# Optimization experiments

Measured on AMD Instinct MI355X. Metric: run time of the kernel, lower is better.

## Reference

```python
"""Hybrid decoder trunk: DEPTH layers of a macaron hybrid block whose token-mixing width is split
into two parallel head groups (Hymba style): a native-sparse-attention group (compressed /
selected / sliding-window branches with ALiBi) and an HGRN2 gated-linear-recurrence group.

Input : x (BATCH, SEQ, D_MODEL) float32 plus per-layer parameters (stacked on a leading DEPTH axis).
Output: (BATCH, SEQ, D_MODEL) float32, after a final RMSNorm.
"""
import jax, jax.numpy as jnp
from jax import lax
import numpy as np

D_MODEL = 1024
BATCH = 4
SEQ = 4096
DEPTH = 2

D_MIX = D_MODEL
EPS = 1e-6
NEG = -1e30
FORCE = 1e6
F_FLOOR = 1e-30
NSA_HEADS = 8
NSA_KV_GROUPS = 2
NSA_HD = 64
CMP_LEN = 32
CMP_STRIDE = 16
CMP_HID = 256
SEL_BLOCK = 64
SEL_TOPK = 16
SEL_QBLOCK = 32
WINDOW = 512
WIN_QBLOCK = 128
HG_HEADS = 4
HG_DK = 128
HG_DV = 128
HG_CHUNK = 64
D_FF = 2752

NSA_WIDTH = NSA_HEADS * NSA_HD
HG_WIDTH = HG_HEADS * HG_DV
KV_W = NSA_KV_GROUPS * NSA_HD
IN_SIZES = (NSA_WIDTH, KV_W, KV_W, KV_W, KV_W, KV_W, KV_W, NSA_HEADS * 3,
            HG_HEADS * HG_DK, HG_HEADS * HG_DK, HG_WIDTH, HG_WIDTH)
IN_COLS = sum(IN_SIZES)
IN_SPLITS = tuple(int(v) for v in np.cumsum(IN_SIZES)[:-1])


def rms_norm(x, g):
    xf = x.astype(jnp.float32)
    y = xf * lax.rsqrt(jnp.mean(xf * xf, axis=-1, keepdims=True) + EPS)
    return (y * g.astype(jnp.float32)).astype(x.dtype)


def swiglu(x, w_gu, w_down):
    gate, up = jnp.split(x @ w_gu, 2, axis=-1)
    return (jax.nn.silu(gate) * up) @ w_down


def alibi_slopes(n):
    return jnp.asarray([2.0 ** (-8.0 * (i + 1) / n) for i in range(n)], dtype=jnp.float32)


def compress(kv, pos_emb, w1, w2):
    B, S, G, dk = kv.shape
    chunks = kv.reshape(B, S // CMP_STRIDE, CMP_STRIDE, G, dk)
    blocks = jnp.concatenate([chunks[:, :-1], chunks[:, 1:]], axis=2) + pos_emb[:, None, :]
    nb = blocks.shape[1]
    flat = blocks.transpose(0, 1, 3, 2, 4).reshape(B, nb, G, CMP_LEN * dk)
    return jax.nn.gelu(flat @ w1) @ w2


def nsa_group(q, k_c, v_c, k_s, v_s, k_w, v_w, gate_logits,
              cmp_pos_k, cmp_pos_v, cmp_k_w1, cmp_k_w2, cmp_v_w1, cmp_v_w2):
    B, S = q.shape[:2]
    G, Hg, dk = NSA_KV_GROUPS, NSA_HEADS // NSA_KV_GROUPS, NSA_HD
    scale = dk ** -0.5
    slopes = alibi_slopes(NSA_HEADS).reshape(G, Hg)
    q5 = q.reshape(B, S, G, Hg, dk)
    kv4 = lambda t: t.reshape(B, S, G, dk)
    pos = jnp.arange(S, dtype=jnp.int32)

    kc = compress(kv4(k_c), cmp_pos_k, cmp_k_w1, cmp_k_w2)
    vc = compress(kv4(v_c), cmp_pos_v, cmp_v_w1, cmp_v_w2)
    nb = kc.shape[1]
    blk_end = jnp.arange(nb, dtype=jnp.int32) * CMP_STRIDE + (CMP_LEN - 1)
    dist_c = pos[:, None] - blk_end[None, :]
    s_c = jnp.einsum('bsgnd,bcgd->bsgnc', q5, kc).astype(jnp.float32) * scale
    s_c = s_c - slopes[:, :, None] * dist_c.astype(jnp.float32)[:, None, None, :]
    s_c = jnp.where((dist_c >= 0)[:, None, None, :], s_c, NEG)
    p_c = jax.nn.softmax(s_c, axis=-1)
    p_c = jnp.where((pos >= CMP_LEN - 1)[:, None, None, None], p_c, 0.0)
    o_cmp = jnp.einsum('bsgnc,bcgd->bsgnd', p_c.astype(vc.dtype), vc)

    imp = p_c.sum(axis=3)
    padded = jnp.pad(imp, ((0, 0), (0, 0), (0, 0), (1, 1)))
    chunk_imp = padded[..., :-1] + padded[..., 1:]
    ns = S // SEL_BLOCK
    p_slc = chunk_imp.reshape(B, S, G, ns, SEL_BLOCK // CMP_STRIDE).sum(-1)
    blk = jnp.arange(ns, dtype=jnp.int32)
    cur = pos // SEL_BLOCK
    forced = (blk[None] == 0) | (blk[None] == cur[:, None]) | (blk[None] == cur[:, None] - 1)
    causal = blk[None] * SEL_BLOCK <= pos[:, None]
    score = jnp.where(forced[:, None], FORCE, jnp.where(causal[:, None], p_slc, NEG))
    n_sel = min(SEL_TOPK, ns)
    _, sel_idx = lax.top_k(score, n_sel)

    k_blocks = kv4(k_s).reshape(B, ns, SEL_BLOCK, G, dk).transpose(0, 3, 1, 2, 4)
    v_blocks = kv4(v_s).reshape(B, ns, SEL_BLOCK, G, dk).transpose(0, 3, 1, 2, 4)
    nq = S // SEL_QBLOCK
    b_ix = jnp.arange(B)[:, None, None, None]
    g_ix = jnp.arange(G)[None, None, :, None]
    l_ar = jnp.arange(SEL_BLOCK, dtype=jnp.int32)

    def sel_step(args):
        qb, idx, qi = args
        kg = k_blocks[b_ix, g_ix, idx]
        vg = v_blocks[b_ix, g_ix, idx]
        s = jnp.einsum('btgnd,btgkld->btgnkl', qb, kg).astype(jnp.float32) * scale
        qpos = qi * SEL_QBLOCK + jnp.arange(SEL_QBLOCK, dtype=jnp.int32)
        kpos = idx[..., None] * SEL_BLOCK + l_ar
        dist = qpos[None, :, None, None, None] - kpos
        s = s - slopes[None, None, :, :, None, None] * dist.astype(jnp.float32)[:, :, :, None]
        s = jnp.where((dist >= 0)[:, :, :, None], s, NEG)
        p = jax.nn.softmax(s.reshape(s.shape[:4] + (-1,)), axis=-1).reshape(s.shape)
        return jnp.einsum('btgnkl,btgkld->btgnd', p.astype(vg.dtype), vg)

    o_sel = lax.map(sel_step, (q5.reshape(B, nq, SEL_QBLOCK, G, Hg, dk).swapaxes(0, 1),
                               sel_idx.reshape(B, nq, SEL_QBLOCK, G, n_sel).swapaxes(0, 1),
                               jnp.arange(nq, dtype=jnp.int32)))
    o_sel = o_sel.swapaxes(0, 1).reshape(B, S, G, Hg, dk)

    nwq = S // WIN_QBLOCK
    n_kb = WINDOW // WIN_QBLOCK + 1
    kw_len = n_kb * WIN_QBLOCK

    def band(t):
        tp = jnp.pad(kv4(t), ((0, 0), (WINDOW, 0), (0, 0), (0, 0)))
        tp = tp.reshape(B, nwq + WINDOW // WIN_QBLOCK, WIN_QBLOCK, G, dk)
        return jnp.concatenate([tp[:, j:j + nwq] for j in range(n_kb)], axis=2).swapaxes(0, 1)

    def win_step(args):
        qb, kb, vb, qi = args
        s = jnp.einsum('btgnd,bkgd->btgnk', qb, kb).astype(jnp.float32) * scale
        qpos = qi * WIN_QBLOCK + jnp.arange(WIN_QBLOCK, dtype=jnp.int32)
        kpos = qi * WIN_QBLOCK - WINDOW + jnp.arange(kw_len, dtype=jnp.int32)
        dist = qpos[:, None] - kpos[None, :]
        valid = (dist >= 0) & (dist < WINDOW) & (kpos >= 0)[None, :]
        s = s - slopes[None, None, :, :, None] * dist.astype(jnp.float32)[None, :, None, None, :]
        s = jnp.where(valid[None, :, None, None, :], s, NEG)
        p = jax.nn.softmax(s, axis=-1)
        return jnp.einsum('btgnk,bkgd->btgnd', p.astype(vb.dtype), vb)

    o_win = lax.map(win_step, (q5.reshape(B, nwq, WIN_QBLOCK, G, Hg, dk).swapaxes(0, 1),
                               band(k_w), band(v_w), jnp.arange(nwq, dtype=jnp.int32)))
    o_win = o_win.swapaxes(0, 1).reshape(B, S, G, Hg, dk)

    g = jax.nn.sigmoid(gate_logits.astype(jnp.float32)).reshape(B, S, G, Hg, 3)
    o = (g[..., 0:1] * o_cmp.astype(jnp.float32) + g[..., 1:2] * o_sel.astype(jnp.float32)
         + g[..., 2:3] * o_win.astype(jnp.float32))
    return o.reshape(B, S, NSA_WIDTH).astype(q.dtype)


def hgrn2_group(q, f_logit, i_in, g_in, lower_bound, out_norm):
    B, S = q.shape[:2]
    H, dk, dv, C = HG_HEADS, HG_DK, HG_DV, HG_CHUNK
    qf = jax.nn.silu(q.astype(jnp.float32)).reshape(B, S, H, dk)
    lb = lower_bound.astype(jnp.float32)
    z = f_logit.astype(jnp.float32)
    f = lb + (1.0 - lb) * jax.nn.sigmoid(z)
    logf = jnp.log(jnp.maximum(f, F_FLOOR)).reshape(B, S, H, dk)
    kf = ((1.0 - lb) * jax.nn.sigmoid(-z)).reshape(B, S, H, dk)
    vf = i_in.astype(jnp.float32).reshape(B, S, H, dv)
    nc = S // C
    to_chunks = lambda t: t.reshape(B, nc, C, H, t.shape[-1]).transpose(1, 0, 3, 2, 4)
    tril = jnp.tril(jnp.ones((C, C), dtype=bool))

    def step(state, inp):
        qc, kc, vc, lf = inp
        b = jnp.cumsum(lf, axis=2)
        decay = b[:, :, :, None, :] - b[:, :, None, :, :]
        decay = jnp.exp(jnp.where(tril[:, :, None], decay, NEG))
        a = jnp.einsum('bhtd,bhtsd,bhsd->bhts', qc, decay, kc)
        o_intra = jnp.einsum('bhts,bhsv->bhtv', a, vc)
        o_inter = jnp.einsum('bhtd,bhdv->bhtv', qc * jnp.exp(b), state)
        b_last = b[:, :, -1]
        new_state = (jnp.exp(b_last)[..., None] * state
                     + jnp.einsum('bhsd,bhsv->bhdv', kc * jnp.exp(b_last[:, :, None] - b), vc))
        return new_state, o_intra + o_inter

    state0 = jnp.zeros((B, H, dk, dv), jnp.float32)
    _, o = lax.scan(step, state0, (to_chunks(qf), to_chunks(kf), to_chunks(vf), to_chunks(logf)))
    o = o.transpose(1, 0, 3, 2, 4).reshape(B, S, H, dv)
    o = o * lax.rsqrt(jnp.mean(o * o, axis=-1, keepdims=True) + EPS) * out_norm.astype(jnp.float32)
    o = o.reshape(B, S, HG_WIDTH) * jax.nn.silu(g_in.astype(jnp.float32))
    return o.astype(q.dtype)


def hybrid_mixer(h, w_in, cmp_pos_k, cmp_pos_v, cmp_k_w1, cmp_k_w2, cmp_v_w1, cmp_v_w2,
                 lower_bound, hg_norm, w_out):
    parts = jnp.split(h @ w_in, IN_SPLITS, axis=-1)
    nq, k_c, v_c, k_s, v_s, k_w, v_w, gl, hq, hf, hi, hg = parts
    o_nsa = nsa_group(nq, k_c, v_c, k_s, v_s, k_w, v_w, gl,
                      cmp_pos_k, cmp_pos_v, cmp_k_w1, cmp_k_w2, cmp_v_w1, cmp_v_w2)
    o_hg = hgrn2_group(hq, hf, hi, hg, lower_bound, hg_norm)
    return jnp.concatenate([o_nsa, o_hg], axis=-1) @ w_out


def setup_inputs(seed: int = 0) -> dict:
    key = jax.random.key(seed)
    ks = jax.random.split(key, 20)
    nrm = lambda k, shape, s: jax.random.normal(k, shape, jnp.float32) * s
    gain = lambda k, shape: 1.0 + 0.02 * jax.random.normal(k, shape, jnp.float32)
    L = DEPTH
    return {
        "x": jax.random.normal(ks[0], (BATCH, SEQ, D_MODEL), jnp.float32),
        "ffn1_norm": gain(ks[1], (L, D_MODEL)),
        "ffn1_w_gu": nrm(ks[2], (L, D_MODEL, 2 * D_FF), D_MODEL ** -0.5),
        "ffn1_w_down": nrm(ks[3], (L, D_FF, D_MODEL), D_FF ** -0.5),
        "mix_norm": gain(ks[4], (L, D_MODEL)),
        "w_in": nrm(ks[5], (L, D_MODEL, IN_COLS), D_MODEL ** -0.5),
        "cmp_pos_k": nrm(ks[6], (L, CMP_LEN, NSA_HD), 0.02),
        "cmp_pos_v": nrm(ks[7], (L, CMP_LEN, NSA_HD), 0.02),
        "cmp_k_w1": nrm(ks[8], (L, CMP_LEN * NSA_HD, CMP_HID), (CMP_LEN * NSA_HD) ** -0.5),
        "cmp_k_w2": nrm(ks[9], (L, CMP_HID, NSA_HD), CMP_HID ** -0.5),
        "cmp_v_w1": nrm(ks[10], (L, CMP_LEN * NSA_HD, CMP_HID), (CMP_LEN * NSA_HD) ** -0.5),
        "cmp_v_w2": nrm(ks[11], (L, CMP_HID, NSA_HD), CMP_HID ** -0.5),
        "hgrn_lower_bound": nrm(ks[12], (L, HG_HEADS * HG_DK), 0.1),
        "hgrn_out_norm": gain(ks[13], (L, HG_DV)),
        "w_out": nrm(ks[14], (L, D_MIX, D_MODEL), D_MIX ** -0.5),
        "ffn2_norm": gain(ks[15], (L, D_MODEL)),
        "ffn2_w_gu": nrm(ks[16], (L, D_MODEL, 2 * D_FF), D_MODEL ** -0.5),
        "ffn2_w_down": nrm(ks[17], (L, D_FF, D_MODEL), D_FF ** -0.5),
        "final_norm": gain(ks[18], (D_MODEL,)),
    }


def reference(x, ffn1_norm, ffn1_w_gu, ffn1_w_down, mix_norm, w_in, cmp_pos_k, cmp_pos_v,
              cmp_k_w1, cmp_k_w2, cmp_v_w1, cmp_v_w2, hgrn_lower_bound, hgrn_out_norm, w_out,
              ffn2_norm, ffn2_w_gu, ffn2_w_down, final_norm):
    lb_sm = jax.nn.softmax(hgrn_lower_bound.astype(jnp.float32), axis=0)
    lower_bounds = jnp.cumsum(lb_sm, axis=0) - lb_sm[0]
    h = x
    for l in range(DEPTH):
        h = h + 0.5 * swiglu(rms_norm(h, ffn1_norm[l]), ffn1_w_gu[l], ffn1_w_down[l])
        h = h + hybrid_mixer(rms_norm(h, mix_norm[l]), w_in[l], cmp_pos_k[l], cmp_pos_v[l],
                             cmp_k_w1[l], cmp_k_w2[l], cmp_v_w1[l], cmp_v_w2[l],
                             lower_bounds[l], hgrn_out_norm[l], w_out[l])
        h = h + 0.5 * swiglu(rms_norm(h, ffn2_norm[l]), ffn2_w_gu[l], ffn2_w_down[l])
    return rms_norm(h, final_norm)
```

## Files before the change

kernel.hip:

```cpp
#include <hip/hip_runtime.h>
#include <hip/hip_cooperative_groups.h>
#include <cstdio>
#include <cstdint>
namespace cg = cooperative_groups;
namespace pg8 {
#define PG8_LAS __attribute__((address_space(3)))
typedef unsigned short bf16_t;
typedef short bf16x8 __attribute__((ext_vector_type(8)));
typedef float f32x4 __attribute__((ext_vector_type(4)));
typedef unsigned u32x4 __attribute__((ext_vector_type(4)));
constexpr int BM = 256, BK = 64, HALF = 128, HTB = HALF * BK * 2  , STAGE_BYTES = 8 * HTB, NXCD = 8, WGM = 8;

__host__ __device__ __forceinline__ int lds_byte(int r, int c) { const int st = (r >> 4) * 2 + (c >> 5), rr = r & 15, cc = c & 31, ob = rr * 64 + cc * 2; return st * 1024 + (ob ^ (((ob >> 9) & 1) << 5)); }
__host__ __device__ __forceinline__ void stage_rc(int b, int& R, int& C) { const int st = b / 1024, sb = b % 1024, swz = sb ^ (((sb >> 9) & 1) << 5); R = (st >> 1) * 16 + swz / 64; C = (st & 1) * 32 + (swz % 64) / 2; }
__host__ __device__ __forceinline__ int perm32(int rho) { const int n = rho >> 4, i = rho & 15; return 8 * (i >> 2) + 4 * n + (i & 3); }

struct Unit { int pm, pn; };
struct Gemm { const bf16_t* A; const bf16_t* Bt; int M, N, K; };

struct StaticOrder {
    int nM, nN, nwg, G, c;
    __host__ __device__ void init(int M, int N, int G_, int c_) { nM = M / BM; nN = N / BM; nwg = nM * nN; G = G_; c = c_; }
    __host__ __device__ bool next(int i, Unit& u) const {
        const long L = (long)i * G + c; if (L >= nwg) return false;
        int wgid = (int)L; { const int q = nwg / NXCD, r = nwg % NXCD, xcd = wgid % NXCD, off = wgid / NXCD; wgid = (xcd < r ? xcd * (q + 1) : r * (q + 1) + (xcd - r) * q) + off; }
        const int nig = WGM * nN, gid = wgid / nig, fm = gid * WGM, gsz = (nM - fm) < WGM ? (nM - fm) : WGM;
        u.pm = fm + ((wgid % nig) % gsz); u.pn = (wgid % nig) / gsz; return true;
    }
    __device__ __forceinline__ void a_ready(const Unit&) const {}
    __device__ __forceinline__ void done(const Unit&) const {}
};

__device__ __forceinline__ unsigned cvt_pk_bf16(float lo, float hi) { unsigned r; asm volatile("v_cvt_pk_bf16_f32 %0, %1, %2" : "=v"(r) : "v"(lo), "v"(hi)); return r; }
template <class Epi, class Sched, bool ALIGN_EPI = false, bool SP2 = false>
__device__ __forceinline__ void gemm_phase(PG8_LAS unsigned char* lds, const Gemm g, const Sched& S, const Epi& E) {
    int tid_l = threadIdx.x; asm volatile("" : "+v"(tid_l)); const int tid = tid_l, wid = __builtin_amdgcn_readfirstlane(tid >> 6), lane = tid & 63, wr = wid >> 2, wc = wid & 3, fr = lane & 15, fq = lane >> 4;
    const int K = g.K, nt = K / BK;
    unsigned voffA[2], voffB[2];
#pragma unroll
    for (int i = 0; i < 2; ++i) { int R, C; stage_rc(tid * 16 + i * 8192, R, C); const int Rb = Epi::PERM ? ((R & ~31) + perm32(R & 31)) : R;
        voffA[i] = (unsigned)(R * K + C) * 2u; voffB[i] = (unsigned)(Rb * K + C) * 2u; }
    const size_t kstep = (size_t)(BK * 2);
    const size_t hstep = (size_t)HALF * K * 2;
    const size_t tstep = 2 * hstep;
    const unsigned ldsw = (unsigned)wid * 1024u;
    const int aoff = lds_byte(wr * 64 + fr, fq * 8), boff = lds_byte(wc * 32 + fr, fq * 8);
#define PG8_SA(b, h) (((b) * 2 + (h)) * HTB)
#define PG8_SB(b, h) ((4 + (b) * 2 + (h)) * HTB)
#define PG8_STAGE(bufoff, gbase, voff) do { _Pragma("unroll") for (int _i = 0; _i < 2; ++_i) \
        __builtin_amdgcn_global_load_lds((const unsigned*)((const char*)(gbase) + (voff)[_i]), (PG8_LAS unsigned*)(lds + (bufoff) + ldsw + _i * 8192), 16, 0, 0); } while (0)
#define PG8_LDA(dst, b, h) do { _Pragma("unroll") for (int m = 0; m < 4; ++m) _Pragma("unroll") for (int k = 0; k < 2; ++k) dst[m][k] = *(const PG8_LAS bf16x8*)(lds + PG8_SA(b, h) + aoff + m * 2048 + k * 1024); } while (0)
#define PG8_LDB(dst, b, h) do { _Pragma("unroll") for (int n = 0; n < 2; ++n) _Pragma("unroll") for (int k = 0; k < 2; ++k) dst[n][k] = *(const PG8_LAS bf16x8*)(lds + PG8_SB(b, h) + boff + n * 2048 + k * 1024); } while (0)
#define PG8_MMA(ai, bj, At, Bt) do { __builtin_amdgcn_s_setprio(1); _Pragma("unroll") for (int m = 0; m < 4; ++m) _Pragma("unroll") for (int n = 0; n < 2; ++n) _Pragma("unroll") for (int k = 0; k < 2; ++k) \
        acc[ai][bj][m][n] = __builtin_amdgcn_mfma_f32_16x16x32_bf16(Bt[n][k], At[m][k], acc[ai][bj][m][n], 0, 0, 0); __builtin_amdgcn_s_setprio(0); } while (0)
#define PG8_WAIT_V(n) asm volatile("s_waitcnt vmcnt(" #n ")" ::: "memory")
#define PG8_WAIT_L(n) asm volatile("s_waitcnt lgkmcnt(" #n ")" ::: "memory")
#define PG8_BAR __builtin_amdgcn_s_barrier()
#define PG8_SCHED __builtin_amdgcn_sched_barrier(0)
    Unit cur, nxt; int ui = 0;
    if (!S.next(0, cur)) return;
    f32x4 acc[2][2][4][2];
#pragma unroll
    for (int a = 0; a < 2; ++a)
#pragma unroll
        for (int b = 0; b < 2; ++b)
#pragma unroll
            for (int m = 0; m < 4; ++m)
#pragma unroll
                for (int n = 0; n < 2; ++n) acc[a][b][m][n] = (f32x4){0.f, 0.f, 0.f, 0.f};
    bf16x8 At[4][2], B0[2][2], B1[2][2];
    const char* cA = (const char*)g.A + (size_t)cur.pm * tstep; const char* cB = (const char*)g.Bt + (size_t)cur.pn * tstep;
    S.a_ready(cur);
    if constexpr (SP2) {
        PG8_STAGE(PG8_SB(0, 0), cB, voffB); PG8_STAGE(PG8_SB(0, 1), cB + hstep, voffB); PG8_STAGE(PG8_SA(0, 0), cA, voffA); PG8_STAGE(PG8_SA(0, 1), cA + hstep, voffA);
        if (wr == 1) PG8_BAR;
        PG8_WAIT_V(2); PG8_BAR;
        PG8_STAGE(PG8_SB(1, 0), cB + kstep, voffB); PG8_STAGE(PG8_SA(1, 0), cA + kstep, voffA); PG8_STAGE(PG8_SB(1, 1), cB + hstep + kstep, voffB);
        PG8_WAIT_V(6); PG8_BAR;
    } else {
        PG8_STAGE(PG8_SB(0, 0), cB, voffB); PG8_STAGE(PG8_SA(0, 0), cA, voffA); PG8_STAGE(PG8_SB(0, 1), cB + hstep, voffB); PG8_STAGE(PG8_SA(0, 1), cA + hstep, voffA);
        if (wr == 1) PG8_BAR;
        PG8_WAIT_V(4); PG8_BAR;
        PG8_STAGE(PG8_SB(1, 0), cB + kstep, voffB); PG8_STAGE(PG8_SA(1, 0), cA + kstep, voffA); PG8_STAGE(PG8_SB(1, 1), cB + hstep + kstep, voffB);
        PG8_WAIT_V(6); PG8_BAR;
    }
    for (;;) {
        const bool has_next = S.next(ui + 1, nxt);
        const char* nA = has_next ? (const char*)g.A + (size_t)nxt.pm * tstep : cA; const char* nB = has_next ? (const char*)g.Bt + (size_t)nxt.pn * tstep : cB;
        for (int t = 0; t < nt; t += 2) {
            const bool last = (t == nt - 2);
            const char* a1 = cA + (size_t)(t + 1) * kstep;
            const char* a2 = last ? nA : cA + (size_t)(t + 2) * kstep; const char* b2 = last ? nB : cB + (size_t)(t + 2) * kstep;
            const char* a3 = a2 + kstep; const char* b3 = b2 + kstep;
            if (last && has_next) S.a_ready(nxt);
            if constexpr (SP2) {
            PG8_LDB(B0, 0, 0); PG8_LDB(B1, 0, 1); PG8_SCHED; PG8_LDA(At, 0, 0); PG8_STAGE(PG8_SA(1, 1), a1 + hstep, voffA);
            PG8_WAIT_V(8); PG8_WAIT_L(0); PG8_BAR; PG8_MMA(0, 0, At, B0); PG8_MMA(0, 1, At, B1); PG8_BAR; PG8_SCHED;
            PG8_LDA(At, 0, 1); PG8_STAGE(PG8_SB(0, 0), b2, voffB); PG8_STAGE(PG8_SB(0, 1), b2 + hstep, voffB); PG8_STAGE(PG8_SA(0, 0), a2, voffA);
            PG8_WAIT_V(8); PG8_WAIT_L(0); PG8_BAR; PG8_MMA(1, 0, At, B0); PG8_MMA(1, 1, At, B1); PG8_BAR; PG8_SCHED;
            PG8_LDB(B0, 1, 0); PG8_LDB(B1, 1, 1); PG8_SCHED; PG8_LDA(At, 1, 0); PG8_STAGE(PG8_SA(0, 1), a2 + hstep, voffA);
            PG8_WAIT_V(8); PG8_WAIT_L(0); PG8_BAR; PG8_MMA(0, 0, At, B0); PG8_MMA(0, 1, At, B1); PG8_BAR; PG8_SCHED;
            PG8_LDA(At, 1, 1); PG8_STAGE(PG8_SB(1, 0), b3, voffB); PG8_STAGE(PG8_SB(1, 1), b3 + hstep, voffB); PG8_STAGE(PG8_SA(1, 0), a3, voffA);
            PG8_WAIT_V(8); PG8_WAIT_L(0); PG8_BAR; PG8_MMA(1, 0, At, B0); PG8_MMA(1, 1, At, B1); PG8_BAR; PG8_SCHED;
            } else {
            PG8_LDB(B0, 0, 0); PG8_SCHED; PG8_LDA(At, 0, 0); PG8_STAGE(PG8_SA(1, 1), a1 + hstep, voffA);
            PG8_WAIT_L(8); PG8_BAR; PG8_WAIT_L(0); PG8_MMA(0, 0, At, B0); PG8_BAR; PG8_SCHED;
            PG8_LDB(B1, 0, 1); PG8_STAGE(PG8_SB(0, 0), b2, voffB);
            PG8_BAR; PG8_WAIT_L(0); PG8_MMA(0, 1, At, B1); PG8_BAR;
            PG8_LDA(At, 0, 1); PG8_STAGE(PG8_SA(0, 0), a2, voffA);
            PG8_BAR; PG8_WAIT_L(0); PG8_MMA(1, 0, At, B0); PG8_BAR; PG8_SCHED;
            PG8_STAGE(PG8_SB(0, 1), b2 + hstep, voffB);
            PG8_WAIT_V(6); PG8_BAR; PG8_MMA(1, 1, At, B1); PG8_BAR;
            PG8_LDB(B0, 1, 0); PG8_SCHED; PG8_LDA(At, 1, 0); PG8_STAGE(PG8_SA(0, 1), a2 + hstep, voffA);
            PG8_WAIT_L(8); PG8_BAR; PG8_WAIT_L(0); PG8_MMA(0, 0, At, B0); PG8_BAR; PG8_SCHED;
            PG8_LDB(B1, 1, 1); PG8_STAGE(PG8_SB(1, 0), b3, voffB);
            PG8_BAR; PG8_WAIT_L(0); PG8_MMA(0, 1, At, B1); PG8_BAR;
            PG8_LDA(At, 1, 1); PG8_STAGE(PG8_SA(1, 0), a3, voffA);
            PG8_BAR; PG8_WAIT_L(0); PG8_MMA(1, 0, At, B0); PG8_BAR; PG8_SCHED;
            PG8_STAGE(PG8_SB(1, 1), b3 + hstep, voffB);
            PG8_WAIT_V(6); PG8_BAR; PG8_MMA(1, 1, At, B1); PG8_BAR;
            }
        }
        if constexpr (ALIGN_EPI) { if (wr == 0) PG8_BAR; }
        if constexpr (!Epi::AFTER_DRAIN) { E(acc, cur, wr, wc, fr, fq); S.done(cur); }
        if (!has_next) break;
#pragma unroll
        for (int a = 0; a < 2; ++a)
#pragma unroll
            for (int b = 0; b < 2; ++b)
#pragma unroll
                for (int m = 0; m < 4; ++m)
#pragma unroll
                    for (int n = 0; n < 2; ++n) acc[a][b][m][n] = (f32x4){0.f, 0.f, 0.f, 0.f};
        cur = nxt; cA = nA; cB = nB; ++ui;
        if constexpr (ALIGN_EPI) { if (wr == 1) PG8_BAR; }
    }
    PG8_WAIT_V(0);
    if constexpr (!ALIGN_EPI) { if (wr == 0) PG8_BAR; }
    PG8_BAR;
    if constexpr (Epi::AFTER_DRAIN) { E.fused(acc, cur, wr, wc, fr, fq, lds, wid, lane); S.done(cur); }
#undef PG8_SA
#undef PG8_SB
#undef PG8_STAGE
#undef PG8_LDA
#undef PG8_LDB
#undef PG8_MMA
#undef PG8_WAIT_V
#undef PG8_WAIT_L
#undef PG8_BAR
#undef PG8_SCHED
}
}

#define LAS __attribute__((address_space(3)))
typedef unsigned short bf16;
typedef short bf16x8 __attribute__((ext_vector_type(8)));
typedef short s16x4 __attribute__((ext_vector_type(4)));
typedef float f32x4 __attribute__((ext_vector_type(4)));
typedef float f32x2 __attribute__((ext_vector_type(2)));
typedef float f32x16 __attribute__((ext_vector_type(16)));
typedef unsigned u32x4 __attribute__((ext_vector_type(4)));
typedef unsigned u32x2 __attribute__((ext_vector_type(2)));

constexpr int T = 16384, SEQ = 4096, DM = 1024, FF = 2752, FFP = 2816, NGU = 5632, NIN = 3584, NINSRC = 3352;
constexpr int PW = 2816, FW = 544;
constexpr float EPS = 1e-6f, LOG2E = 1.4426950408889634f, NEGB = -1e30f;
constexpr int PC_Q = 0, PC_KC = 512, PC_VC = 640, PC_KS = 768, PC_VS = 896, PC_KW = 1024, PC_VW = 1152, PC_HQ = 1280, PC_HI = 1792, PC_HG = 2304;
constexpr int FC_HF = 0, FC_GATE = 512;

constexpr size_t MiB = 1u << 20;
constexpr size_t W_GU1 = 0, W_DN1 = 11 * MiB, W_IN = W_DN1 + 5 * MiB + MiB / 2, W_OUT = W_IN + 7 * MiB, W_GU2 = W_OUT + 2 * MiB, W_DN2 = W_GU2 + 11 * MiB,
                 W_C1K = W_DN2 + 5 * MiB + MiB / 2, W_C1V = W_C1K + MiB, W_C2K = W_C1V + MiB, W_C2V = W_C2K + 32768;
constexpr size_t WS_SSQ = 45 * MiB, WS_KC = 46 * MiB, WS_VC = WS_KC + 262144, WS_DC = WS_VC + 262144, WS_CB = 47 * MiB, WS_LB = WS_CB + 32768;
constexpr size_t WS_HB = 49 * MiB, WS_MIX = 81 * MiB, WS_P = 113 * MiB, WS_F = 201 * MiB, WS_QG = 235 * MiB, WS_END = 251 * MiB;
constexpr size_t WS_BAR = WS_LB + 4096;
static_assert(W_C2V + 32768 <= WS_SSQ, "weights fit");
constexpr int LDS_BYTES = 147456;

__device__ __forceinline__ unsigned pk_bf16(float lo, float hi) {
    typedef __bf16 b2 __attribute__((ext_vector_type(2)));
    f32x2 v = {lo, hi}; b2 b = __builtin_convertvector(v, b2); return __builtin_bit_cast(unsigned, b);
}
__device__ __forceinline__ float bflo(unsigned u) { return __uint_as_float(u << 16); }
__device__ __forceinline__ float bfhi(unsigned u) { return __uint_as_float(u & 0xffff0000u); }
__device__ __forceinline__ float fexp2(float x) { return __builtin_amdgcn_exp2f(x); }
__device__ __forceinline__ float fexp(float x) { return __builtin_amdgcn_exp2f(x * LOG2E); }
__device__ __forceinline__ float frcp(float x) { return __builtin_amdgcn_rcpf(x); }
__device__ __forceinline__ float sigmoidf_(float x) { return frcp(1.0f + fexp(-x)); }
__device__ __forceinline__ float siluf_(float x) { return x * sigmoidf_(x); }
__device__ __forceinline__ float gelu_tanh(float x) { const float u = 0.7978845608028654f * (x + 0.044715f * x * x * x); return x * sigmoidf_(2.0f * u); }
__device__ __forceinline__ float wave_sum(float v) {
#pragma unroll
    for (int o = 1; o < 64; o <<= 1) v += __shfl_xor(v, o);
    return v;
}
__device__ __forceinline__ f32x4 mfma16(bf16x8 a, bf16x8 b, f32x4 c) { return __builtin_amdgcn_mfma_f32_16x16x32_bf16(a, b, c, 0, 0, 0); }
__device__ __forceinline__ f32x16 mfma32(bf16x8 a, bf16x8 b, f32x16 c) { return __builtin_amdgcn_mfma_f32_32x32x16_bf16(a, b, c, 0, 0, 0); }
__device__ __forceinline__ float rstd_of(const float* ssq, int row) {
    const f32x4* p = (const f32x4*)(ssq + (unsigned)(row * 16));
    const f32x4 a = p[0], b = p[1], c = p[2], d = p[3];
    const float s = ((a[0] + a[1]) + (a[2] + a[3])) + ((b[0] + b[1]) + (b[2] + b[3])) + ((c[0] + c[1]) + (c[2] + c[3])) + ((d[0] + d[1]) + (d[2] + d[3]));
    return 1.0f / sqrtf(s * (1.0f / DM) + EPS);
}

namespace pg8 {
struct EpiGU {
    static constexpr bool PERM = true, AFTER_DRAIN = false;
    bf16_t* act; const float* ssq;
    __device__ __forceinline__ void operator()(const f32x4 (&acc)[2][2][4][2], const Unit& u, int wr, int wc, int fr, int fq) const {
        int row0 = u.pm * BM + wr * 64 + fr; asm volatile("" : "+v"(row0)); const int col = u.pn * 128 + wc * 32 + 8 * fq;
        float rsv[2][4];
#pragma unroll
        for (int ai = 0; ai < 2; ++ai)
#pragma unroll
            for (int m = 0; m < 4; ++m) { rsv[ai][m] = rstd_of(ssq, row0 + ai * HALF + m * 16); asm volatile("" : "+v"(rsv[ai][m]) :: "memory"); }
#pragma unroll
        for (int ai = 0; ai < 2; ++ai)
#pragma unroll
            for (int m = 0; m < 4; ++m) {
                const int row = row0 + ai * HALF + m * 16; const float rs = rsv[ai][m];
                float a[8];
#pragma unroll
                for (int n = 0; n < 2; ++n)
#pragma unroll
                    for (int i = 0; i < 4; ++i) { const float g = acc[ai][0][m][n][i] * rs, up = acc[ai][1][m][n][i] * rs; a[n * 4 + i] = siluf_(g) * up; }
                u32x4 w; w.x = pk_bf16(a[0], a[1]); w.y = pk_bf16(a[2], a[3]); w.z = pk_bf16(a[4], a[5]); w.w = pk_bf16(a[6], a[7]);
                *(u32x4*)(act + (unsigned)(row * FFP + col)) = w;
                asm volatile("" ::: "memory");
            }
    }
};
struct EpiIN {
    static constexpr bool PERM = true, AFTER_DRAIN = false;
    bf16_t* P; float* F; const float* ssq;
    __device__ __forceinline__ void operator()(const f32x4 (&acc)[2][2][4][2], const Unit& u, int wr, int wc, int fr, int fq) const {
        int row0 = u.pm * BM + wr * 64 + fr; asm volatile("" : "+v"(row0)); const int pn = u.pn;
        const bool isf = (pn == 7 || pn == 8 || pn == 13);
        const int pbase = (pn < 7 ? 256 * pn : 256 * (pn - 2)); const float sc = pn < 2 ? 0.125f : 1.0f;
        const int fbase = (pn == 13) ? 512 : 256 * (pn - 7);
        float rsv[2][4];
#pragma unroll
        for (int ai = 0; ai < 2; ++ai)
#pragma unroll
            for (int m = 0; m < 4; ++m) { rsv[ai][m] = rstd_of(ssq, row0 + ai * HALF + m * 16) * sc; asm volatile("" : "+v"(rsv[ai][m]) :: "memory"); }
#pragma unroll
        for (int ai = 0; ai < 2; ++ai)
#pragma unroll
            for (int m = 0; m < 4; ++m) {
                const int row = row0 + ai * HALF + m * 16; const float rs = rsv[ai][m];
#pragma unroll
                for (int bj = 0; bj < 2; ++bj) {
                    const int c = bj * HALF + wc * 32 + 8 * fq;
                    const f32x4 v0 = acc[ai][bj][m][0] * rs, v1 = acc[ai][bj][m][1] * rs;
                    if (isf) {
                        if (pn != 13 || c < 32) { float* d = F + (unsigned)(row * FW + fbase + c); *(f32x4*)d = v0; *(f32x4*)(d + 4) = v1; }
                    } else {
                        u32x4 w; w.x = pk_bf16(v0[0], v0[1]); w.y = pk_bf16(v0[2], v0[3]); w.z = pk_bf16(v1[0], v1[1]); w.w = pk_bf16(v1[2], v1[3]);
                        *(u32x4*)(P + (unsigned)(row * PW + pbase + c)) = w;
                    }
                }
                asm volatile("" ::: "memory");
            }
    }
};
struct EpiRES {
    static constexpr bool PERM = false, AFTER_DRAIN = false;
    const float* hsrc; float* h; bf16_t* hb; float* ssq; float alpha;
    __device__ __forceinline__ void operator()(const f32x4 (&acc)[2][2][4][2], const Unit& u, int wr, int wc, int fr, int fq) const {
        int row0 = u.pm * BM + wr * 64 + fr; asm volatile("" : "+v"(row0)); const int col0 = u.pn * BM + wc * 32 + 4 * fq;
#pragma unroll
        for (int ai = 0; ai < 2; ++ai)
#pragma unroll
            for (int m = 0; m < 4; ++m) {
                const int row = row0 + ai * HALF + m * 16; float sq = 0.f;
#pragma unroll
                for (int bj = 0; bj < 2; ++bj)
#pragma unroll
                    for (int n = 0; n < 2; ++n) {
                        const unsigned off = (unsigned)(row * DM + col0 + bj * HALF + n * 16);
                        const f32x4 o = *(const f32x4*)(hsrc + off) + acc[ai][bj][m][n] * alpha;
                        *(f32x4*)(h + off) = o;
                        u32x2 w; w.x = pk_bf16(o[0], o[1]); w.y = pk_bf16(o[2], o[3]); *(u32x2*)(hb + off) = w;
                        sq += (o[0] * o[0] + o[1] * o[1]) + (o[2] * o[2] + o[3] * o[3]);
                    }
                sq += __shfl_xor(sq, 16); sq += __shfl_xor(sq, 32);
                if (fq == 0) ssq[(unsigned)(row * 16 + u.pn * 4 + wc)] = sq;
                asm volatile("" ::: "memory");
            }
    }
};
}

__device__ __forceinline__ int map_col(int mode, int n, int N) {
    if (mode == 0) return n < N ? n : -1;
    if (mode == 1) { const int t = n >> 8, r = n & 255, c = 128 * t + (r & 127); return c < FF ? (r < 128 ? c : FF + c) : -1; }
    if (n < 1280) return n;
    if (n < 3328) return n + 24;
    if (n < 3352) return 1280 + (n - 3328);
    return -1;
}
__device__ __forceinline__ void conv_item(const float* W, int K, int N, const float* gain, bf16* WT, int KP, int mode, LAS float* scr, int item, int lane) {
    const int kblks = KP >> 6, nb = item / kblks, kb = item - nb * kblks, k0 = 64 * kb, n0 = 64 * nb;
    const int l16 = lane & 15, kq = lane >> 4;
    const int src = map_col(mode, n0 + 4 * l16, N);
    f32x4 v[16];
#pragma unroll
    for (int i = 0; i < 16; ++i) {
        const int k = k0 + 4 * i + kq;
        v[i] = (f32x4){0.f, 0.f, 0.f, 0.f};
        if (src >= 0 && k < K) { v[i] = *(const f32x4*)(W + (size_t)k * N + src); if (gain) v[i] = v[i] * gain[k]; }
    }
#pragma unroll
    for (int i = 0; i < 16; ++i) {
        LAS float* d = scr + (4 * i + kq) * 65 + 4 * l16;
        d[0] = v[i][0]; d[1] = v[i][1]; d[2] = v[i][2]; d[3] = v[i][3];
    }
    asm volatile("s_waitcnt lgkmcnt(0)" ::: "memory");
    const int c = lane & 7;
#pragma unroll
    for (int j = 0; j < 8; ++j) {
        const int n = (lane >> 3) + 8 * j; const LAS float* s = scr + (8 * c) * 65 + n;
        u32x4 o; o.x = pk_bf16(s[0 * 65], s[1 * 65]); o.y = pk_bf16(s[2 * 65], s[3 * 65]); o.z = pk_bf16(s[4 * 65], s[5 * 65]); o.w = pk_bf16(s[6 * 65], s[7 * 65]);
        *(u32x4*)(WT + (size_t)(n0 + n) * KP + k0 + 8 * c) = o;
    }
    asm volatile("s_waitcnt lgkmcnt(0)" ::: "memory");
}

struct Args { const float* in[19]; float* out; unsigned char* ws; int ph_lo, ph_hi; };

__device__ __forceinline__ void prologue(const Args& A, unsigned char* ws, int layer, LAS unsigned char* lds, int tid, int wave, int lane) {
    LAS float* scr = (LAS float*)(lds + wave * 16640);
    const int gw = blockIdx.x * 8 + wave, NGW = gridDim.x * 8;
    constexpr int I_GU = (NGU / 64) * (DM / 64), I_DN = (DM / 64) * (FFP / 64), I_IN = (NIN / 64) * (DM / 64), I_OUT = (DM / 64) * (DM / 64), I_C1 = (256 / 64) * (2048 / 64), I_C2 = (64 / 64) * (256 / 64);
    constexpr int NITEMS = 2 * I_GU + 2 * I_DN + I_IN + I_OUT + 2 * I_C1 + 2 * I_C2;
    const size_t lgu = (size_t)layer * DM * 2 * FF, ldn = (size_t)layer * FF * DM;
    for (int it = gw; it < NITEMS; it += NGW) {
        int r = it;
        if (r < I_GU) { conv_item(A.in[2] + lgu, DM, 2 * FF, A.in[1] + layer * DM, (bf16*)(ws + W_GU1), DM, 1, scr, r, lane); continue; } r -= I_GU;
        if (r < I_GU) { conv_item(A.in[16] + lgu, DM, 2 * FF, A.in[15] + layer * DM, (bf16*)(ws + W_GU2), DM, 1, scr, r, lane); continue; } r -= I_GU;
        if (r < I_DN) { conv_item(A.in[3] + ldn, FF, DM, nullptr, (bf16*)(ws + W_DN1), FFP, 0, scr, r, lane); continue; } r -= I_DN;
        if (r < I_DN) { conv_item(A.in[17] + ldn, FF, DM, nullptr, (bf16*)(ws + W_DN2), FFP, 0, scr, r, lane); continue; } r -= I_DN;
        if (r < I_IN) { conv_item(A.in[5] + (size_t)layer * DM * NINSRC, DM, NINSRC, A.in[4] + layer * DM, (bf16*)(ws + W_IN), DM, 2, scr, r, lane); continue; } r -= I_IN;
        if (r < I_OUT) { conv_item(A.in[14] + (size_t)layer * DM * DM, DM, DM, nullptr, (bf16*)(ws + W_OUT), DM, 0, scr, r, lane); continue; } r -= I_OUT;
        if (r < I_C1) { conv_item(A.in[8] + (size_t)layer * 2048 * 256, 2048, 256, nullptr, (bf16*)(ws + W_C1K), 2048, 0, scr, r, lane); continue; } r -= I_C1;
        if (r < I_C1) { conv_item(A.in[10] + (size_t)layer * 2048 * 256, 2048, 256, nullptr, (bf16*)(ws + W_C1V), 2048, 0, scr, r, lane); continue; } r -= I_C1;
        if (r < I_C2) { conv_item(A.in[9] + (size_t)layer * 256 * 64, 256, 64, nullptr, (bf16*)(ws + W_C2K), 256, 0, scr, r, lane); continue; } r -= I_C2;
        conv_item(A.in[11] + (size_t)layer * 256 * 64, 256, 64, nullptr, (bf16*)(ws + W_C2V), 256, 0, scr, r, lane);
    }
    if (layer == 0) {
        bf16* hb = (bf16*)(ws + WS_HB); float* ssq = (float*)(ws + WS_SSQ); const float* x = A.in[0];
        for (int row = gw; row < T; row += NGW) {
            const f32x4* xr = (const f32x4*)(x + (size_t)row * DM) + lane; float s = 0.f;
            u32x2* o = (u32x2*)(hb + (size_t)row * DM) + lane;
#pragma unroll
            for (int j = 0; j < 4; ++j) { const f32x4 v = xr[64 * j]; s += (v[0] * v[0] + v[1] * v[1]) + (v[2] * v[2] + v[3] * v[3]); u32x2 w; w.x = pk_bf16(v[0], v[1]); w.y = pk_bf16(v[2], v[3]); o[64 * j] = w; }
            s = wave_sum(s);
            if (lane < 16) ssq[(size_t)row * 16 + lane] = lane == 0 ? s : 0.f;
        }
    }
    __syncthreads();
    const int bx = (int)gridDim.x - 1 - (int)blockIdx.x;
    if (bx < 32) {
        const int kv = bx & 1, part = bx >> 1;
        const float* pos = A.in[kv == 0 ? 6 : 7] + (size_t)layer * 2048; const float* w1 = A.in[kv == 0 ? 8 : 10] + (size_t)layer * 2048 * 256;
        const int n = tid & 255, half = tid >> 8; float s = 0.f;
        const int j0 = part * 128 + half * 64;
#pragma unroll 16
        for (int j = j0; j < j0 + 64; ++j) s += pos[j] * w1[(size_t)j * 256 + n];
        LAS float* red = (LAS float*)(lds + 8 * 16640);
        if (half) red[n] = s;
        __syncthreads();
        if (!half) ((float*)(ws + WS_CB))[(part * 2 + kv) * 256 + n] = s + red[n];
    } else if (bx == 32) {
        const float* lbp = A.in[12]; float v = 0.f;
        if (layer == 1) { const float a0 = lbp[tid], a1 = lbp[512 + tid]; v = 1.0f / (1.0f + expf(a0 - a1)); }
        ((float*)(ws + WS_LB))[tid] = v;
    }
}

__device__ __forceinline__ void compress_item(unsigned char* ws, int ci, LAS unsigned char* lds, int tid, int wave, int lane) {
    asm volatile("" : "+v"(tid)); lane = tid & 63;
    const int kv = ci >> 6, r0 = (ci & 63) * 32, rr = lane & 15, quad = lane >> 4;
    const bf16* P = (const bf16*)(ws + WS_P); const bf16* w1t = (const bf16*)(ws + (kv ? W_C1V : W_C1K)); const bf16* w2t = (const bf16*)(ws + (kv ? W_C2V : W_C2K));
    const float* cb = (const float*)(ws + WS_CB) + kv * 256;
    LAS bf16* HID = (LAS bf16*)lds;
    const bf16* ap[2]; const bf16* bp[2];
#pragma unroll
    for (int i = 0; i < 2; ++i) {
        const int r = r0 + 16 * i + rr, b = r >> 9, nb = (r >> 1) & 255, g = r & 1;
        ap[i] = P + (size_t)(b * SEQ + nb * 16) * PW + PC_KC + kv * 128 + g * 64 + 8 * quad;
        bp[i] = w1t + (size_t)(32 * wave + 16 * i + rr) * 2048 + 8 * quad;
    }
    const int nbmax_tok = T - 1;
    f32x4 acc[2][2];
#pragma unroll
    for (int i = 0; i < 2; ++i)
#pragma unroll
        for (int j = 0; j < 2; ++j) acc[i][j] = (f32x4){0.f, 0.f, 0.f, 0.f};
    __syncthreads();
#pragma unroll 4
    for (int ks = 0; ks < 64; ++ks) {
        const int l = ks >> 1, dd = 32 * (ks & 1);
        bf16x8 a[2], b[2];
#pragma unroll
        for (int i = 0; i < 2; ++i) {
            const int r = r0 + 16 * i + rr, bb = r >> 9, nb = (r >> 1) & 255;
            int tok = bb * SEQ + nb * 16 + l; const int back = tok > nbmax_tok ? tok - nbmax_tok : 0;
            a[i] = *(const bf16x8*)(ap[i] + (size_t)l * PW + dd - (size_t)back * PW);
            b[i] = *(const bf16x8*)(bp[i] + 32 * ks);
        }
#pragma unroll
        for (int i = 0; i < 2; ++i)
#pragma unroll
            for (int j = 0; j < 2; ++j) acc[i][j] = mfma16(a[i], b[j], acc[i][j]);
    }
#pragma unroll
    for (int i = 0; i < 2; ++i)
#pragma unroll
        for (int j = 0; j < 2; ++j) {
            const int n = 32 * wave + 16 * j + rr; float bias = 0.f;
#pragma unroll
            for (int pp = 0; pp < 16; ++pp) bias += cb[pp * 512 + n];
#pragma unroll
            for (int e = 0; e < 4; ++e) { const int row = 16 * i + 4 * quad + e; HID[row * 264 + n] = (bf16)(pk_bf16(gelu_tanh(acc[i][j][e] + bias), 0.f) & 0xffffu); }
        }
    __syncthreads();
    {
        const int rti = wave >> 2, cti = wave & 3; f32x4 o = (f32x4){0.f, 0.f, 0.f, 0.f};
#pragma unroll
        for (int ks = 0; ks < 8; ++ks) {
            const bf16x8 a = *(const LAS bf16x8*)(HID + (16 * rti + rr) * 264 + 32 * ks + 8 * quad);
            const bf16x8 b = *(const bf16x8*)(w2t + (size_t)(16 * cti + rr) * 256 + 32 * ks + 8 * quad);
            o = mfma16(a, b, o);
        }
        bf16* dst = (bf16*)(ws + (kv ? WS_VC : WS_KC));
#pragma unroll
        for (int e = 0; e < 4; ++e) {
            const int r = r0 + 16 * rti + 4 * quad + e, b = r >> 9, nb = (r >> 1) & 255, g = r & 1;
            dst[((size_t)(b * 2 + g) * 256 + nb) * 64 + 16 * cti + rr] = nb == 255 ? (bf16)0 : (bf16)(pk_bf16(o[e], 0.f) & 0xffffu);
        }
    }
}

__device__ __forceinline__ void hg_step1(unsigned char* ws, int item, LAS unsigned char* lds, int tid, int wave, int lane) {
    asm volatile("" : "+v"(tid)); lane = tid & 63;
    const int ch = item & 63, bh = item >> 6, h = bh & 3, b = bh >> 2, tok0 = b * SEQ + ch * 64;
    bf16* P = (bf16*)(ws + WS_P); const float* F = (const float*)(ws + WS_F); bf16* MIX = (bf16*)(ws + WS_MIX); bf16* S = (bf16*)(ws + WS_HB);
    float* DC = (float*)(ws + WS_DC); const float* LB = (const float*)(ws + WS_LB);
    LAS float* Bc = (LAS float*)lds;
    LAS float* TOT = (LAS float*)(lds + 33792);
    LAS bf16* Qh = (LAS bf16*)(lds + 35840);
    LAS bf16* Kh = (LAS bf16*)(lds + 53248);
    LAS bf16* KgT = (LAS bf16*)(lds + 70656);
    LAS bf16* VT = (LAS bf16*)(lds + 89088);
    LAS bf16* Am = (LAS bf16*)(lds + 107520);
    const int rr = lane & 15, quad = lane >> 4;
    __syncthreads();
#pragma unroll
    for (int i = 0; i < 4; ++i) {
        const int qi = tid + 512 * i, t = qi >> 5, d = (qi & 31) * 4;
        const f32x4 z = *(const f32x4*)(F + (size_t)(tok0 + t) * FW + FC_HF + h * 128 + d);
        const f32x4 lb = *(const f32x4*)(LB + h * 128 + d);
        f32x4 lf;
#pragma unroll
        for (int e = 0; e < 4; ++e) { const float f = lb[e] + (1.0f - lb[e]) * sigmoidf_(z[e]); lf[e] = __logf(fmaxf(f, 1e-30f)); }
        *(LAS f32x4*)(Bc + t * 132 + d) = lf;
    }
    __syncthreads();
    {
        const int d = tid & 127, part = tid >> 7; float run = 0.f;
#pragma unroll
        for (int t = 0; t < 16; ++t) { run += Bc[(16 * part + t) * 132 + d]; Bc[(16 * part + t) * 132 + d] = run; }
        TOT[part * 128 + d] = run;
        __syncthreads();
        float off = 0.f;
        for (int p = 0; p < part; ++p) off += TOT[p * 128 + d];
        if (part > 0) {
#pragma unroll
            for (int t = 0; t < 16; ++t) Bc[(16 * part + t) * 132 + d] += off;
        }
    }
    __syncthreads();
#pragma unroll
    for (int i = 0; i < 4; ++i) {
        const int qi = tid + 512 * i, t = qi >> 5, d = (qi & 31) * 4;
        const f32x4 z = *(const f32x4*)(F + (size_t)(tok0 + t) * FW + FC_HF + h * 128 + d);
        const f32x4 lb = *(const f32x4*)(LB + h * 128 + d);
        bf16* prow = P + (size_t)(tok0 + t) * PW + h * 128 + d;
        const u32x2 hq = *(const u32x2*)(prow + PC_HQ), hi = *(const u32x2*)(prow + PC_HI);
        const f32x4 bb = *(const LAS f32x4*)(Bc + t * 132 + d), mm = *(const LAS f32x4*)(Bc + 31 * 132 + d), bl = *(const LAS f32x4*)(Bc + 63 * 132 + d);
        const float qv[4] = {bflo(hq.x), bfhi(hq.x), bflo(hq.y), bfhi(hq.y)};
        float qh[4], kh[4], qg[4], kg[4];
#pragma unroll
        for (int e = 0; e < 4; ++e) {
            const float qs = siluf_(qv[e]), kf = (1.0f - lb[e]) * sigmoidf_(-z[e]);
            qh[e] = qs * fexp(bb[e] - mm[e]); kh[e] = kf * fexp(mm[e] - bb[e]); qg[e] = qs * fexp(bb[e]); kg[e] = kf * fexp(bl[e] - bb[e]);
        }
        u32x2 w; w.x = pk_bf16(qh[0], qh[1]); w.y = pk_bf16(qh[2], qh[3]); *(LAS u32x2*)(Qh + t * 136 + d) = w;
        w.x = pk_bf16(kh[0], kh[1]); w.y = pk_bf16(kh[2], kh[3]); *(LAS u32x2*)(Kh + t * 136 + d) = w;
        w.x = pk_bf16(qg[0], qg[1]); w.y = pk_bf16(qg[2], qg[3]); *(u32x2*)((bf16*)(ws + WS_QG) + (size_t)(tok0 + t) * 512 + h * 128 + d) = w;
        const unsigned k01 = pk_bf16(kg[0], kg[1]), k23 = pk_bf16(kg[2], kg[3]);
        KgT[(d + 0) * 72 + t] = (bf16)(k01 & 0xffffu); KgT[(d + 1) * 72 + t] = (bf16)(k01 >> 16); KgT[(d + 2) * 72 + t] = (bf16)(k23 & 0xffffu); KgT[(d + 3) * 72 + t] = (bf16)(k23 >> 16);
        VT[(d + 0) * 72 + t] = (bf16)(hi.x & 0xffffu); VT[(d + 1) * 72 + t] = (bf16)(hi.x >> 16); VT[(d + 2) * 72 + t] = (bf16)(hi.y & 0xffffu); VT[(d + 3) * 72 + t] = (bf16)(hi.y >> 16);
        if (t == 63) { f32x4 dcv;
#pragma unroll
            for (int e = 0; e < 4; ++e) dcv[e] = fexp(bl[e]);
            *(f32x4*)(DC + (size_t)item * 128 + d) = dcv; }
    }
    __syncthreads();
    {
        const int ti = wave >> 1;
#pragma unroll
        for (int q = 0; q < 2; ++q) {
            const int si = (wave & 1) * 2 + q; f32x4 acc = (f32x4){0.f, 0.f, 0.f, 0.f};
            if (si <= ti) {
#pragma unroll
                for (int ks = 0; ks < 4; ++ks) {
                    const bf16x8 a = *(const LAS bf16x8*)(Qh + (16 * ti + rr) * 136 + 32 * ks + 8 * quad);
                    const bf16x8 bq = *(const LAS bf16x8*)(Kh + (16 * si + rr) * 136 + 32 * ks + 8 * quad);
                    acc = mfma16(a, bq, acc);
                }
            }
#pragma unroll
            for (int e = 0; e < 4; ++e) { const int t = 16 * ti + 4 * quad + e, s = 16 * si + rr; const float v = (s <= t) ? acc[e] : 0.f; Am[t * 72 + s] = (bf16)(pk_bf16(v, 0.f) & 0xffffu); }
        }
    }
    __syncthreads();
    {
        const int ti = wave & 3;
#pragma unroll
        for (int q = 0; q < 4; ++q) {
            const int vi = (wave >> 2) * 4 + q; f32x4 acc = (f32x4){0.f, 0.f, 0.f, 0.f};
#pragma unroll
            for (int ks = 0; ks < 2; ++ks) {
                const bf16x8 a = *(const LAS bf16x8*)(VT + (16 * vi + rr) * 72 + 32 * ks + 8 * quad);
                const bf16x8 bq = *(const LAS bf16x8*)(Am + (16 * ti + rr) * 72 + 32 * ks + 8 * quad);
                acc = mfma16(a, bq, acc);
            }
            u32x2 w; w.x = pk_bf16(acc[0], acc[1]); w.y = pk_bf16(acc[2], acc[3]);
            *(u32x2*)(MIX + (size_t)(tok0 + 16 * ti + rr) * DM + 512 + h * 128 + 16 * vi + 4 * quad) = w;
        }
#pragma unroll
        for (int vi = 0; vi < 8; ++vi) {
            f32x4 acc = (f32x4){0.f, 0.f, 0.f, 0.f};
#pragma unroll
            for (int ks = 0; ks < 2; ++ks) {
                const bf16x8 a = *(const LAS bf16x8*)(KgT + (16 * wave + rr) * 72 + 32 * ks + 8 * quad);
                const bf16x8 bq = *(const LAS bf16x8*)(VT + (16 * vi + rr) * 72 + 32 * ks + 8 * quad);
                acc = mfma16(a, bq, acc);
            }
            u32x2 w; w.x = pk_bf16(acc[0], acc[1]); w.y = pk_bf16(acc[2], acc[3]);
            *(u32x2*)(S + (size_t)item * 16384 + (16 * vi + rr) * 128 + 16 * wave + 4 * quad) = w;
        }
    }
}
__device__ __forceinline__ void hg_scan(unsigned char* ws, int tid) {
    bf16* S = (bf16*)(ws + WS_HB); const float* DC = (const float*)(ws + WS_DC);
    for (int gt = blockIdx.x * 512 + tid; gt < 131072; gt += gridDim.x * 512) {
        const int bh = gt >> 13, e = (gt & 8191) * 2, d = e & 127;
        float s0 = 0.f, s1 = 0.f;
        unsigned* p = (unsigned*)(S + (size_t)bh * 64 * 16384 + e); const float* dc = DC + (size_t)bh * 64 * 128 + d;
        unsigned sv[16]; f32x2 dv[16];
#pragma unroll
        for (int j = 0; j < 16; ++j) { sv[j] = p[(size_t)j * 8192]; dv[j] = *(const f32x2*)(dc + j * 128); }
#pragma unroll 1
        for (int cb = 0; cb < 4; ++cb) {
            unsigned nsv[16]; f32x2 ndv[16];
            if (cb < 3) {
#pragma unroll
                for (int j = 0; j < 16; ++j) { nsv[j] = p[(size_t)(16 * cb + 16 + j) * 8192]; ndv[j] = *(const f32x2*)(dc + (16 * cb + 16 + j) * 128); }
            }
#pragma unroll
            for (int j = 0; j < 16; ++j) {
                p[(size_t)(16 * cb + j) * 8192] = pk_bf16(s0, s1);
                s0 = dv[j][0] * s0 + bflo(sv[j]); s1 = dv[j][1] * s1 + bfhi(sv[j]);
            }
            if (cb < 3) {
#pragma unroll
                for (int j = 0; j < 16; ++j) { sv[j] = nsv[j]; dv[j] = ndv[j]; }
            }
        }
    }
}
__device__ __forceinline__ void hg_step3(unsigned char* ws, const float* onorm, int item, LAS unsigned char* lds, int tid, int wave, int lane) {
    asm volatile("" : "+v"(tid)); lane = tid & 63;
    const int ch = item & 63, bh = item >> 6, h = bh & 3, b = bh >> 2, tok0 = b * SEQ + ch * 64;
    const bf16* P = (const bf16*)(ws + WS_P); bf16* MIX = (bf16*)(ws + WS_MIX); const bf16* S = (const bf16*)(ws + WS_HB) + (size_t)item * 16384;
    LAS float* red = (LAS float*)lds;
    const int rr = lane & 15, quad = lane >> 4, ti = wave & 3, vh = wave >> 2, t = 16 * ti + rr, tok = tok0 + t;
    bf16x8 bq[4];
#pragma unroll
    for (int ks = 0; ks < 4; ++ks) bq[ks] = *(const bf16x8*)((const bf16*)(ws + WS_QG) + (size_t)tok * 512 + h * 128 + 32 * ks + 8 * quad);
    f32x4 o[4]; float sq = 0.f;
#pragma unroll
    for (int q = 0; q < 4; ++q) {
        const int vi = 4 * vh + q; f32x4 acc = (f32x4){0.f, 0.f, 0.f, 0.f};
#pragma unroll
        for (int ks = 0; ks < 4; ++ks) { const bf16x8 a = *(const bf16x8*)(S + (16 * vi + rr) * 128 + 32 * ks + 8 * quad); acc = mfma16(a, bq[ks], acc); }
        const u32x2 oi = *(const u32x2*)(MIX + (size_t)tok * DM + 512 + h * 128 + 16 * vi + 4 * quad);
        acc[0] += bflo(oi.x); acc[1] += bfhi(oi.x); acc[2] += bflo(oi.y); acc[3] += bfhi(oi.y);
        o[q] = acc; sq += (acc[0] * acc[0] + acc[1] * acc[1]) + (acc[2] * acc[2] + acc[3] * acc[3]);
    }
    sq += __shfl_xor(sq, 16); sq += __shfl_xor(sq, 32);
    __syncthreads();
    if (quad == 0) red[vh * 64 + t] = sq;
    __syncthreads();
    const float rs = 1.0f / sqrtf((red[t] + red[64 + t]) * (1.0f / 128.0f) + EPS);
#pragma unroll
    for (int q = 0; q < 4; ++q) {
        const int v = 16 * (4 * vh + q) + 4 * quad;
        const f32x4 on = *(const f32x4*)(onorm + v);
        const u32x2 g = *(const u32x2*)(P + (size_t)tok * PW + PC_HG + h * 128 + v);
        const float r0 = o[q][0] * rs * on[0] * siluf_(bflo(g.x)), r1 = o[q][1] * rs * on[1] * siluf_(bfhi(g.x)), r2 = o[q][2] * rs * on[2] * siluf_(bflo(g.y)), r3 = o[q][3] * rs * on[3] * siluf_(bfhi(g.y));
        u32x2 w; w.x = pk_bf16(r0, r1); w.y = pk_bf16(r2, r3);
        *(u32x2*)(MIX + (size_t)tok * DM + 512 + h * 128 + v) = w;
    }
}

template <int MODE>
__device__ __forceinline__ void nsa_scores(f32x16& p0, f32x16& p1, const LAS unsigned char* Kt, const bf16* qptr, int lane) {
    bf16x8 qf[4];
#pragma unroll
    for (int ks = 0; ks < 4; ++ks) qf[ks] = *(const bf16x8*)(qptr + 16 * ks);
    const LAS unsigned char* kb = Kt + (lane & 31) * 144 + (lane >> 5) * 16;
    p0 = (f32x16){0.f, 0.f, 0.f, 0.f, 0.f, 0.f, 0.f, 0.f, 0.f, 0.f, 0.f, 0.f, 0.f, 0.f, 0.f, 0.f}; p1 = p0;
#pragma unroll
    for (int ks = 0; ks < 4; ++ks) {
        const bf16x8 a0 = *(const LAS bf16x8*)(kb + ks * 32), a1 = *(const LAS bf16x8*)(kb + 32 * 144 + ks * 32);
        p0 = mfma32(a0, qf[ks], p0); p1 = mfma32(a1, qf[ks], p1);
    }
}
template <int MODE>
__device__ __forceinline__ void nsa_bias(f32x16& p0, f32x16& p1, float d0, float sl2, bool blk_ok) {
    constexpr float STR = (MODE == 0) ? 16.f : 1.f;
#pragma unroll
    for (int r = 0; r < 16; ++r) {
        const float c0 = (float)((r & 3) + 8 * (r >> 2)) * STR, c1 = c0 + 32.f * STR;
        const float dist0 = d0 - c0, dist1 = d0 - c1;
        bool v0 = dist0 >= 0.f, v1 = dist1 >= 0.f;
        if (MODE == 1) { v0 = v0 && blk_ok; v1 = v1 && blk_ok; }
        if (MODE == 2) { v0 = v0 && dist0 < 512.f; v1 = v1 && dist1 < 512.f; }
        p0[r] = v0 ? p0[r] * LOG2E - sl2 * dist0 : NEGB;
        p1[r] = v1 ? p1[r] * LOG2E - sl2 * dist1 : NEGB;
    }
}
__device__ __forceinline__ void nsa_softmax_pv(f32x16& p0, f32x16& p1, const LAS unsigned char* Vt, int vpitch, float& m, float& l, f32x16 (&oT)[2], int lane) {
    float mx = NEGB;
#pragma unroll
    for (int r = 0; r < 16; ++r) mx = fmaxf(mx, fmaxf(p0[r], p1[r]));
    mx = fmaxf(mx, __shfl_xor(mx, 32));
    const float mn = fmaxf(m, mx), alpha = fexp2(m - mn); m = mn;
    float ps = 0.f;
#pragma unroll
    for (int r = 0; r < 16; ++r) {
        const float e0 = p0[r] > -1e29f ? fexp2(p0[r] - mn) : 0.f, e1 = p1[r] > -1e29f ? fexp2(p1[r] - mn) : 0.f;
        p0[r] = e0; p1[r] = e1; ps += e0 + e1;
    }
    l = l * alpha + ps;
#pragma unroll
    for (int r = 0; r < 16; ++r) { oT[0][r] *= alpha; oT[1][r] *= alpha; }
    const int hi = lane >> 5;
    const LAS unsigned char* vb = Vt + (lane & 31) * vpitch + hi * 8;
#pragma unroll
    for (int s = 0; s < 4; ++s) {
        bf16x8 bp;
        {
            const f32x16& pp = (s < 2) ? p0 : p1; const int o = 8 * (s & 1);
            const unsigned w0 = pk_bf16(pp[o + 0], pp[o + 1]), w1 = pk_bf16(pp[o + 2], pp[o + 3]), w2 = pk_bf16(pp[o + 4], pp[o + 5]), w3 = pk_bf16(pp[o + 6], pp[o + 7]);
            const u32x4 wv = {w0, w1, w2, w3}; bp = __builtin_bit_cast(bf16x8, wv);
        }
#pragma unroll
        for (int dt = 0; dt < 2; ++dt) {
            const u32x2 lo = *(const LAS u32x2*)(vb + dt * 32 * vpitch + s * 32), hi8 = *(const LAS u32x2*)(vb + dt * 32 * vpitch + s * 32 + 16);
            const u32x4 av = {lo.x, lo.y, hi8.x, hi8.y};
            oT[dt] = mfma32(__builtin_bit_cast(bf16x8, av), bp, oT[dt]);
        }
    }
}

__device__ __forceinline__ void nsa_load_kv(const bf16* P, int tokb, int kcol, int vcol, int tid, u32x4& kr, u32x4& vr) {
    const int row = tid >> 3, ch = tid & 7; const bf16* p = P + (size_t)(tokb + row) * PW + ch * 8;
    kr = *(const u32x4*)(p + kcol); vr = *(const u32x4*)(p + vcol);
}
__device__ __forceinline__ void nsa_store_kv(LAS unsigned char* Kt, LAS unsigned char* Vt, int tid, const u32x4& kr, const u32x4& vr) {
    const int row = tid >> 3, ch = tid & 7;
    *(LAS u32x4*)(Kt + row * 144 + ch * 16) = kr;
    LAS bf16* v = (LAS bf16*)Vt + (ch * 8) * 72 + row;
    v[0 * 72] = (bf16)(vr.x & 0xffffu); v[1 * 72] = (bf16)(vr.x >> 16); v[2 * 72] = (bf16)(vr.y & 0xffffu); v[3 * 72] = (bf16)(vr.y >> 16);
    v[4 * 72] = (bf16)(vr.z & 0xffffu); v[5 * 72] = (bf16)(vr.z >> 16); v[6 * 72] = (bf16)(vr.w & 0xffffu); v[7 * 72] = (bf16)(vr.w >> 16);
}

template <int MODE>
__device__ __forceinline__ void nsa_branch(const bf16* P, unsigned long long blocks, int b, int g, int qpos, float sl2, unsigned long long mymask, const bf16* qf,
                                           LAS unsigned char* lds, int tid, int lane, float& m, float& l, f32x16 (&oT)[2]) {
    const int kcol = (MODE == 1 ? PC_KS : PC_KW) + g * 64, vcol = (MODE == 1 ? PC_VS : PC_VW) + g * 64;
    u32x4 kr, vr; int it = 0;
    int j = blocks ? __builtin_ctzll(blocks) : 0;
    if (blocks) nsa_load_kv(P, b * SEQ + 64 * j, kcol, vcol, tid, kr, vr);
    while (blocks) {
        blocks &= blocks - 1;
        LAS unsigned char* Kt = lds + (it & 1) * 18432; LAS unsigned char* Vt = Kt + 9216;
        nsa_store_kv(Kt, Vt, tid, kr, vr);
        const int jc = j;
        if (blocks) { j = __builtin_ctzll(blocks); nsa_load_kv(P, b * SEQ + 64 * j, kcol, vcol, tid, kr, vr); }
        __syncthreads();
        f32x16 p0, p1;
        nsa_scores<MODE>(p0, p1, Kt, qf, lane);
        const float d0 = (float)(qpos - 64 * jc - 4 * (lane >> 5));
        nsa_bias<MODE>(p0, p1, d0, sl2, (mymask >> jc) & 1ull);
        nsa_softmax_pv(p0, p1, Vt, 144, m, l, oT, lane);
        ++it;
    }
}

__device__ __forceinline__ void nsa_tile(unsigned char* ws, int b, int g, int qt, LAS unsigned char* lds, int tid, int wave, int lane) {
    asm volatile("" : "+v"(tid)); lane = tid & 63;
    const bf16* P = (const bf16*)(ws + WS_P); const float* F = (const float*)(ws + WS_F); bf16* MIX = (bf16*)(ws + WS_MIX);
    const int hh = wave & 3, head = g * 4 + hh, s0 = qt * 64, qpos = s0 + (wave >> 2) * 32 + (lane & 31), tok = b * SEQ + qpos, hi = lane >> 5;
    const float sl2 = exp2f(-(float)(head + 1)) * LOG2E;
    LAS unsigned char* KC = lds; LAS unsigned char* VCT = lds + 36864;
    LAS unsigned* PSLC = (LAS unsigned*)(lds + 70656); LAS unsigned long long* SELM = (LAS unsigned long long*)(lds + 87040); LAS unsigned long long* UM = (LAS unsigned long long*)(lds + 87552);
    __syncthreads();
    {
        const bf16* kc = (const bf16*)(ws + WS_KC) + (size_t)(b * 2 + g) * 256 * 64; const bf16* vc = (const bf16*)(ws + WS_VC) + (size_t)(b * 2 + g) * 256 * 64;
#pragma unroll
        for (int i = 0; i < 4; ++i) {
            const int ci = tid + 512 * i, row = ci >> 3, ch = ci & 7;
            const u32x4 kr = *(const u32x4*)(kc + row * 64 + ch * 8), vr = *(const u32x4*)(vc + row * 64 + ch * 8);
            *(LAS u32x4*)(KC + row * 144 + ch * 16) = kr;
            LAS bf16* v = (LAS bf16*)VCT + (ch * 8) * 264 + row;
            v[0 * 264] = (bf16)(vr.x & 0xffffu); v[1 * 264] = (bf16)(vr.x >> 16); v[2 * 264] = (bf16)(vr.y & 0xffffu); v[3 * 264] = (bf16)(vr.y >> 16);
            v[4 * 264] = (bf16)(vr.z & 0xffffu); v[5 * 264] = (bf16)(vr.z >> 16); v[6 * 264] = (bf16)(vr.w & 0xffffu); v[7 * 264] = (bf16)(vr.w >> 16);
        }
#pragma unroll
        for (int i = 0; i < 8; ++i) PSLC[tid + 512 * i] = 0u;
    }
    const bf16* qf = P + (size_t)tok * PW + PC_Q + head * 64 + 8 * hi;
    const float g0 = sigmoidf_(F[(size_t)tok * FW + FC_GATE + head * 3 + 0]), g1 = sigmoidf_(F[(size_t)tok * FW + FC_GATE + head * 3 + 1]), g2 = sigmoidf_(F[(size_t)tok * FW + FC_GATE + head * 3 + 2]);
    f32x16 outa[2];
    __syncthreads();
    const int cmax = (s0 + 32) >> 4, nblk = (cmax >> 6) + 1 > 4 ? 4 : (cmax >> 6) + 1;
    {
        float m = NEGB, l = 0.f; f32x16 oT[2];
#pragma unroll
        for (int r = 0; r < 16; ++r) { oT[0][r] = 0.f; oT[1][r] = 0.f; }
        for (int blk = 0; blk < nblk; ++blk) {
            f32x16 p0, p1;
            nsa_scores<0>(p0, p1, KC + blk * 64 * 144, qf, lane);
            const float d0 = (float)(qpos - 31 - 16 * (64 * blk + 4 * hi));
            nsa_bias<0>(p0, p1, d0, sl2, true);
            nsa_softmax_pv(p0, p1, VCT + blk * 128, 528, m, l, oT, lane);
        }
        l += __shfl_xor(l, 32);
        const float il = l > 0.f ? 1.0f / l : 0.f, sc = g0 * il;
#pragma unroll
        for (int r = 0; r < 16; ++r) { outa[0][r] = oT[0][r] * sc; outa[1][r] = oT[1][r] * sc; }
        LAS unsigned* prow = PSLC + ((wave >> 2) * 32 + (lane & 31)) * 64;
        for (int blk = 0; blk < nblk; ++blk) {
            f32x16 p0, p1;
            nsa_scores<0>(p0, p1, KC + blk * 64 * 144, qf, lane);
            const float d0 = (float)(qpos - 31 - 16 * (64 * blk + 4 * hi));
            nsa_bias<0>(p0, p1, d0, sl2, true);
#pragma unroll
            for (int t2 = 0; t2 < 2; ++t2)
#pragma unroll
                for (int gq = 0; gq < 4; ++gq) {
                    const f32x16& pp = t2 ? p1 : p0; float e[4];
#pragma unroll
                    for (int i = 0; i < 4; ++i) { const float s = pp[4 * gq + i]; e[i] = s > -1e29f ? fexp2(s - m) * il : 0.f; }
                    const float a = 2.0f * ((e[0] + e[1]) + e[2]) + e[3], c = e[3];
                    const int jb = 16 * blk + 8 * t2 + 2 * gq + hi;
                    if (a > 0.f) atomicAdd((unsigned*)(prow + jb), (unsigned)(a * 268435456.0f + 0.5f));
                    if (c > 0.f && jb < 63) atomicAdd((unsigned*)(prow + jb + 1), (unsigned)(c * 268435456.0f + 0.5f));
                }
        }
    }
    __syncthreads();
    {
        unsigned long long um = 0ull;
        for (int qq = 0; qq < 8; ++qq) {
            const int q = wave * 8 + qq; const unsigned v = PSLC[q * 64 + lane];
            unsigned key;
            if (lane == 0 || lane == qt || lane == qt - 1) key = 0xffffffffu;
            else if (lane <= qt) key = v >= 0xfffffffdu ? 0xfffffffeu : v + 1u;
            else key = 0u;
            int rank = 0;
            for (int i = 0; i < 64; ++i) { const unsigned ki = __shfl(key, i); rank += (ki > key || (ki == key && i < lane)) ? 1 : 0; }
            unsigned long long sel = __ballot(rank < 16);
            sel &= (qt >= 63) ? ~0ull : ((2ull << qt) - 1ull);
            if (lane == 0) SELM[q] = sel;
            um |= sel;
        }
        if (lane == 0) UM[wave] = um;
    }
    __syncthreads();
    unsigned long long ublocks = 0ull;
#pragma unroll
    for (int i = 0; i < 8; ++i) ublocks |= UM[i];
    const unsigned long long mymask = SELM[(wave >> 2) * 32 + (lane & 31)];
    {
        float m = NEGB, l = 0.f; f32x16 oT[2];
#pragma unroll
        for (int r = 0; r < 16; ++r) { oT[0][r] = 0.f; oT[1][r] = 0.f; }
        nsa_branch<1>(P, ublocks, b, g, qpos, sl2, mymask, qf, lds, tid, lane, m, l, oT);
        l += __shfl_xor(l, 32);
        const float sc = l > 0.f ? g1 / l : 0.f;
#pragma unroll
        for (int r = 0; r < 16; ++r) { outa[0][r] += oT[0][r] * sc; outa[1][r] += oT[1][r] * sc; }
    }
    __syncthreads();
    {
        float m = NEGB, l = 0.f; f32x16 oT[2];
#pragma unroll
        for (int r = 0; r < 16; ++r) { oT[0][r] = 0.f; oT[1][r] = 0.f; }
        const int jlo = qt >= 8 ? qt - 8 : 0;
        const unsigned long long upto = (qt >= 63) ? ~0ull : ((2ull << qt) - 1ull);
        const unsigned long long wblocks = upto & ~((1ull << jlo) - 1ull);
        nsa_branch<2>(P, wblocks, b, g, qpos, sl2, 0ull, qf, lds, tid, lane, m, l, oT);
        l += __shfl_xor(l, 32);
        const float sc = l > 0.f ? g2 / l : 0.f;
#pragma unroll
        for (int r = 0; r < 16; ++r) { outa[0][r] += oT[0][r] * sc; outa[1][r] += oT[1][r] * sc; }
    }
#pragma unroll
    for (int dt = 0; dt < 2; ++dt)
#pragma unroll
        for (int gq = 0; gq < 4; ++gq) {
            u32x2 w; w.x = pk_bf16(outa[dt][4 * gq], outa[dt][4 * gq + 1]); w.y = pk_bf16(outa[dt][4 * gq + 2], outa[dt][4 * gq + 3]);
            *(u32x2*)(MIX + (size_t)tok * DM + head * 64 + 32 * dt + 8 * gq + 4 * hi) = w;
        }
}
#define XB_TMO      128
#define XB_XCNT(j)  (256  + 64 * (j))
#define XB_XSUB(j)  (1280 + 64 * (j))
#define XB_XGEN(j)  (2304 + 64 * (j))
#define XB_TOP      3328
#define XB_TOPGEN   3392
#define XCD_BAR_WORDS 3456
#define XB_SPIN_CAP (1u << 18)

__device__ __forceinline__ unsigned xb_ld(unsigned* p)              { return __hip_atomic_load(p, __ATOMIC_RELAXED, __HIP_MEMORY_SCOPE_AGENT); }
__device__ __forceinline__ unsigned xb_add(unsigned* p, unsigned v) { return __hip_atomic_fetch_add(p, v, __ATOMIC_RELAXED, __HIP_MEMORY_SCOPE_AGENT); }
__device__ __forceinline__ unsigned xb_xcc_id() { return (unsigned)__builtin_amdgcn_s_getreg((3 << 11) | 20) & 0xFu; }
#define XB_SPIN(cond, bar) do { unsigned _sp = 0; while (cond) { __builtin_amdgcn_s_sleep(1); \
    if ((++_sp & 255u) == 0u) { if (xb_ld(&(bar)[XB_TMO])) break; if (_sp > XB_SPIN_CAP) { atomicAdd(&(bar)[XB_TMO], 1u); break; } } } } while (0)

struct XcdBarrier {
    unsigned* bar; unsigned x;
    volatile LAS unsigned* st;
};

__device__ __forceinline__ XcdBarrier xcd_barrier_post(unsigned* bar, volatile LAS unsigned* st) {
    XcdBarrier b; b.bar = bar; b.x = xb_xcc_id(); b.st = st;
    if (threadIdx.x == 0) (void)xb_add(&bar[XB_XCNT(b.x)], 1u);
    return b;
}
__device__ __forceinline__ void xcd_barrier_complete(unsigned* bar, unsigned x, unsigned& nloc, unsigned& nx) {
    const unsigned G = gridDim.x * gridDim.y * gridDim.z;
    unsigned sum, cnt, mine, sp = 0u;
    for (;;) {
        sum = 0u; cnt = 0u; mine = 0u;
#pragma unroll
        for (unsigned j = 0; j < 16; ++j) { const unsigned c = xb_ld(&bar[XB_XCNT(j)]); sum += c; cnt += (c > 0u) ? 1u : 0u; mine = (j == x) ? c : mine; }
        if (sum == G) break;
        __builtin_amdgcn_s_sleep(1);
        if ((++sp & 255u) == 0u) { if (xb_ld(&bar[XB_TMO])) break; if (sp > XB_SPIN_CAP) { atomicAdd(&bar[XB_TMO], 1u); break; } }
    }
    nloc = mine > 0u ? mine : 1u; nx = cnt > 0u ? cnt : 1u;
}

__device__ __forceinline__ void xcd_barrier(const XcdBarrier& b) {
    asm volatile("s_waitcnt vmcnt(0)" ::: "memory");
    __syncthreads();
    if (threadIdx.x == 0) {
        unsigned* bar = b.bar;
        __builtin_amdgcn_s_waitcnt(0);
        unsigned nloc = b.st[0], nx = b.st[1];
        if (nloc == 0u) { xcd_barrier_complete(bar, b.x, nloc, nx); b.st[0] = nloc; b.st[1] = nx; }
        const unsigned old = xb_add(&bar[XB_XSUB(b.x)], 1u);
        const unsigned gen = old / nloc;
        if (old + 1u == (gen + 1u) * nloc) {
            __builtin_amdgcn_fence(__ATOMIC_RELEASE, "agent");
            asm volatile("s_waitcnt vmcnt(0)" ::: "memory");
            const unsigned og = xb_add(&bar[XB_TOP], 1u);
            const unsigned tg = og / nx;
            if (og + 1u == (tg + 1u) * nx) xb_add(&bar[XB_TOPGEN], 1u);
            else XB_SPIN(xb_ld(&bar[XB_TOPGEN]) == tg, bar);
            __builtin_amdgcn_fence(__ATOMIC_ACQUIRE, "agent");
            xb_add(&bar[XB_XGEN(b.x)], 1u);
            asm volatile("s_waitcnt vmcnt(0)" ::: "memory");
        } else {
            XB_SPIN(xb_ld(&bar[XB_XGEN(b.x)]) == gen, bar);
            __builtin_amdgcn_fence(__ATOMIC_ACQUIRE, "agent");
            asm volatile("s_waitcnt vmcnt(0)" ::: "memory");
        }
    }
    __syncthreads();
}

#ifndef PROBE_REP
#define PROBE_REP 0
#endif
template <class Tp> __device__ __forceinline__ Tp* launder(Tp* p) { unsigned long long v = (unsigned long long)p; asm volatile("" : "+s"(v)); return (Tp*)v; }
__global__ void __launch_bounds__(512, 2) hymba_fwd(Args A) {
    extern __shared__ __attribute__((aligned(16))) unsigned char smem[];
    LAS unsigned char* lds = (LAS unsigned char*)smem;
    cg::grid_group grid = cg::this_grid();
    const int tid0 = threadIdx.x, wave = __builtin_amdgcn_readfirstlane(tid0 >> 6);
    unsigned char* ws0 = A.ws;
#define HB ((bf16*)(ws + WS_HB))
#define MIX ((bf16*)(ws + WS_MIX))
#define Pb ((bf16*)(ws + WS_P))
#define Fb ((float*)(ws + WS_F))
#define SSQ ((float*)(ws + WS_SSQ))
    float* H = A.out;
    const int lo = A.ph_lo, hi = A.ph_hi; int ph = 0;
    volatile LAS unsigned* xst = (volatile LAS unsigned*)(lds + LDS_BYTES - 64);
    if (tid0 < 2) xst[tid0] = 0u;
    __syncthreads();
    const XcdBarrier xbar = xcd_barrier_post((unsigned*)(ws0 + WS_BAR), xst);
#define PH_BEGIN if (ph >= lo && ph < hi) { int tid = tid0; asm volatile("" : "+v"(tid)); const int lane = tid & 63; unsigned char* ws = launder(ws0);
#define PH_END } if (ph >= lo && ph + 1 < hi) { if (ph == lo) grid.sync(); else xcd_barrier(xbar); } ++ph;

    for (int layer = 0; layer < 2; ++layer) {
        PH_BEGIN for (int rp = 0; rp < ((PROBE_REP & 1) ? 2 : 1); ++rp) { prologue(A, ws, layer, lds, tid, wave, lane); __syncthreads(); } PH_END
        PH_BEGIN
            pg8::Gemm g{launder(HB), launder((const bf16*)(ws + W_GU1)), T, NGU, DM}; pg8::StaticOrder S; S.init(T, NGU, gridDim.x, blockIdx.x);
            pg8::EpiGU E{Pb, SSQ};
            for (int rp = 0; rp < ((PROBE_REP & 2) ? 2 : 1); ++rp)
            pg8::gemm_phase<pg8::EpiGU, pg8::StaticOrder, true, true>(lds, g, S, E);
        PH_END
        PH_BEGIN
            pg8::Gemm g{launder(Pb), launder((const bf16*)(ws + W_DN1)), T, DM, FFP}; pg8::StaticOrder S; S.init(T, DM, gridDim.x, blockIdx.x);
            pg8::EpiRES E{layer == 0 ? A.in[0] : H, H, HB, SSQ, 0.5f};
            pg8::gemm_phase<pg8::EpiRES, pg8::StaticOrder, false, true>(lds, g, S, E);
        PH_END
        PH_BEGIN
            pg8::Gemm g{launder(HB), launder((const bf16*)(ws + W_IN)), T, NIN, DM}; pg8::StaticOrder S; S.init(T, NIN, gridDim.x, blockIdx.x);
            pg8::EpiIN E{Pb, Fb, SSQ};
            for (int rp = 0; rp < ((PROBE_REP & 4) ? 2 : 1); ++rp)
            pg8::gemm_phase<pg8::EpiIN, pg8::StaticOrder, true, true>(lds, g, S, E);
        PH_END
        PH_BEGIN
            for (int rp = 0; rp < ((PROBE_REP & 32) ? 2 : 1); ++rp) {
            for (int rq = 0; rq < ((PROBE_REP & 64) ? 2 : 1); ++rq)
            for (int ci = blockIdx.x; ci < 128; ci += gridDim.x) compress_item(ws, ci, lds, tid, wave, lane);
            for (int rq = 0; rq < ((PROBE_REP & 128) ? 2 : 1); ++rq)
            for (int it = blockIdx.x; it < 1024; it += gridDim.x) hg_step1(ws, it, lds, tid, wave, lane);
            }
        PH_END
        PH_BEGIN hg_scan(ws, tid); PH_END
        PH_BEGIN
            for (int rp = 0; rp < ((PROBE_REP & 8) ? 2 : 1); ++rp)
            for (int t = blockIdx.x; t < 256; t += gridDim.x) {
                const int bg = t & 7, qa = t >> 3;
#pragma unroll 1
                for (int rep = 0; rep < 2; ++rep) nsa_tile(ws, bg >> 1, bg & 1, rep ? 63 - qa : qa, lds, tid, wave, lane);
            }
            for (int it = blockIdx.x; it < 1024; it += gridDim.x) hg_step3(ws, A.in[13] + layer * 128, it, lds, tid, wave, lane);
        PH_END
        PH_BEGIN
            pg8::Gemm g{launder(MIX), launder((const bf16*)(ws + W_OUT)), T, DM, DM}; pg8::StaticOrder S; S.init(T, DM, gridDim.x, blockIdx.x);
            pg8::EpiRES E{H, H, HB, SSQ, 1.0f};
            pg8::gemm_phase<pg8::EpiRES, pg8::StaticOrder, false, true>(lds, g, S, E);
        PH_END
        PH_BEGIN
            pg8::Gemm g{launder(HB), launder((const bf16*)(ws + W_GU2)), T, NGU, DM}; pg8::StaticOrder S; S.init(T, NGU, gridDim.x, blockIdx.x);
            pg8::EpiGU E{Pb, SSQ};
            for (int rp = 0; rp < ((PROBE_REP & 2) ? 2 : 1); ++rp)
            pg8::gemm_phase<pg8::EpiGU, pg8::StaticOrder, true, true>(lds, g, S, E);
        PH_END
        PH_BEGIN
            pg8::Gemm g{launder(Pb), launder((const bf16*)(ws + W_DN2)), T, DM, FFP}; pg8::StaticOrder S; S.init(T, DM, gridDim.x, blockIdx.x);
            pg8::EpiRES E{H, H, HB, SSQ, 0.5f};
            pg8::gemm_phase<pg8::EpiRES, pg8::StaticOrder, false, true>(lds, g, S, E);
        PH_END
    }
    PH_BEGIN
        const float* fn = A.in[18];
        for (int row = blockIdx.x * 8 + wave; row < T; row += gridDim.x * 8) {
            const float rs = rstd_of(SSQ, row);
            f32x4* hr = (f32x4*)(H + (size_t)row * DM) + lane; const f32x4* gn = (const f32x4*)fn + lane;
#pragma unroll
            for (int j = 0; j < 4; ++j) hr[64 * j] = hr[64 * j] * rs * gn[64 * j];
        }
    PH_END
#undef HB
#undef MIX
#undef Pb
#undef Fb
#undef SSQ
#undef PH_BEGIN
#undef PH_END
}

extern "C" void kernel_launch(void* const* d_in, const int* in_sizes, int n_in, void* d_out, int out_size, void* d_ws, size_t ws_size, hipStream_t stream) {
    static int grid = 0;
    if (grid == 0) {
        int dev = 0, cus = 0, per_cu = 0;
        hipGetDevice(&dev);
        hipDeviceGetAttribute(&cus, hipDeviceAttributeMultiprocessorCount, dev);
        if (hipFuncSetAttribute((const void*)hymba_fwd, hipFuncAttributeMaxDynamicSharedMemorySize, LDS_BYTES) != hipSuccess) fprintf(stderr, "hipFuncSetAttribute failed\n");
        if (hipOccupancyMaxActiveBlocksPerMultiprocessor(&per_cu, (const void*)hymba_fwd, 512, LDS_BYTES) != hipSuccess || per_cu < 1) { fprintf(stderr, "occupancy query: %d\n", per_cu); per_cu = 1; }
        (void)hipGetLastError();
        grid = cus * 1;
        if (n_in != 19 || ws_size < WS_END) fprintf(stderr, "unexpected n_in %d / ws %zu\n", n_in, ws_size);
    }
    (void)hipMemsetAsync((unsigned char*)d_ws + WS_BAR, 0, XCD_BAR_WORDS * 4, stream);
    Args a{};
    for (int i = 0; i < 19; ++i) a.in[i] = (const float*)d_in[i];
    a.out = (float*)d_out; a.ws = (unsigned char*)d_ws; a.ph_lo = 0; a.ph_hi = 1000;
    void* args[] = {&a};
    hipError_t e = hipLaunchCooperativeKernel((const void*)hymba_fwd, dim3(grid), dim3(512), args, LDS_BYTES, stream);
    if (e != hipSuccess) fprintf(stderr, "cooperative launch failed: %s (grid %d)\n", hipGetErrorString(e), grid);
}
```

Measured before the change: 2.635 ms.

## Reduce row sum-of-squares via LDS, fold ALiBi into score init, skip masks

```diff
diff --git a/kernel.hip b/kernel.hip
--- a/kernel.hip
+++ b/kernel.hip
@@ -196,12 +196,8 @@
 }
 __device__ __forceinline__ f32x4 mfma16(bf16x8 a, bf16x8 b, f32x4 c) { return __builtin_amdgcn_mfma_f32_16x16x32_bf16(a, b, c, 0, 0, 0); }
 __device__ __forceinline__ f32x16 mfma32(bf16x8 a, bf16x8 b, f32x16 c) { return __builtin_amdgcn_mfma_f32_32x32x16_bf16(a, b, c, 0, 0, 0); }
-__device__ __forceinline__ float rstd_of(const float* ssq, int row) {
-    const f32x4* p = (const f32x4*)(ssq + (unsigned)(row * 16));
-    const f32x4 a = p[0], b = p[1], c = p[2], d = p[3];
-    const float s = ((a[0] + a[1]) + (a[2] + a[3])) + ((b[0] + b[1]) + (b[2] + b[3])) + ((c[0] + c[1]) + (c[2] + c[3])) + ((d[0] + d[1]) + (d[2] + d[3]));
-    return 1.0f / sqrtf(s * (1.0f / DM) + EPS);
-}
+__device__ __forceinline__ float rstd_from(const f32x4 a) { return 1.0f / sqrtf(((a[0] + a[1]) + (a[2] + a[3])) * (1.0f / DM) + EPS); }
+__device__ __forceinline__ float rstd_of(const float* ssq, int row) { return rstd_from(*(const f32x4*)(ssq + (unsigned)(row * 4))); }
 
 namespace pg8 {
 struct EpiGU {
@@ -213,7 +209,7 @@
 #pragma unroll
         for (int ai = 0; ai < 2; ++ai)
 #pragma unroll
-            for (int m = 0; m < 4; ++m) { rsv[ai][m] = rstd_of(ssq, row0 + ai * HALF + m * 16); asm volatile("" : "+v"(rsv[ai][m]) :: "memory"); }
+            for (int m = 0; m < 4; ++m) rsv[ai][m] = rstd_of(ssq, row0 + ai * HALF + m * 16);
 #pragma unroll
         for (int ai = 0; ai < 2; ++ai)
 #pragma unroll
@@ -236,13 +232,13 @@
     __device__ __forceinline__ void operator()(const f32x4 (&acc)[2][2][4][2], const Unit& u, int wr, int wc, int fr, int fq) const {
         int row0 = u.pm * BM + wr * 64 + fr; asm volatile("" : "+v"(row0)); const int pn = u.pn;
         const bool isf = (pn == 7 || pn == 8 || pn == 13);
-        const int pbase = (pn < 7 ? 256 * pn : 256 * (pn - 2)); const float sc = pn < 2 ? 0.125f : 1.0f;
+        const int pbase = (pn < 7 ? 256 * pn : 256 * (pn - 2)); const float sc = pn < 2 ? 0.125f * LOG2E : 1.0f;
         const int fbase = (pn == 13) ? 512 : 256 * (pn - 7);
         float rsv[2][4];
 #pragma unroll
         for (int ai = 0; ai < 2; ++ai)
 #pragma unroll
-            for (int m = 0; m < 4; ++m) { rsv[ai][m] = rstd_of(ssq, row0 + ai * HALF + m * 16) * sc; asm volatile("" : "+v"(rsv[ai][m]) :: "memory"); }
+            for (int m = 0; m < 4; ++m) rsv[ai][m] = rstd_of(ssq, row0 + ai * HALF + m * 16) * sc;
 #pragma unroll
         for (int ai = 0; ai < 2; ++ai)
 #pragma unroll
@@ -264,12 +260,20 @@
     }
 };
 struct EpiRES {
-    static constexpr bool PERM = false, AFTER_DRAIN = false;
+    static constexpr bool PERM = false, AFTER_DRAIN = true;
     const float* hsrc; float* h; bf16_t* hb; float* ssq; float alpha;
-    __device__ __forceinline__ void operator()(const f32x4 (&acc)[2][2][4][2], const Unit& u, int wr, int wc, int fr, int fq) const {
+    __device__ __forceinline__ void fused(f32x4 (&acc)[2][2][4][2], const Unit& u, int wr, int wc, int fr, int fq, PG8_LAS unsigned char* lds, int wid, int lane) const {
         int row0 = u.pm * BM + wr * 64 + fr; asm volatile("" : "+v"(row0)); const int col0 = u.pn * BM + wc * 32 + 4 * fq;
-#pragma unroll
-        for (int ai = 0; ai < 2; ++ai)
+        PG8_LAS float* part = (PG8_LAS float*)lds;
+#pragma unroll
+        for (int ai = 0; ai < 2; ++ai) {
+            f32x4 pre[4][2][2];
+#pragma unroll
+            for (int m = 0; m < 4; ++m)
+#pragma unroll
+                for (int bj = 0; bj < 2; ++bj)
+#pragma unroll
+                    for (int n = 0; n < 2; ++n) pre[m][bj][n] = *(const f32x4*)(hsrc + (unsigned)((row0 + ai * HALF + m * 16) * DM + col0 + bj * HALF + n * 16));
 #pragma unroll
             for (int m = 0; m < 4; ++m) {
                 const int row = row0 + ai * HALF + m * 16; float sq = 0.f;
@@ -278,15 +282,20 @@
 #pragma unroll
                     for (int n = 0; n < 2; ++n) {
                         const unsigned off = (unsigned)(row * DM + col0 + bj * HALF + n * 16);
-                        const f32x4 o = *(const f32x4*)(hsrc + off) + acc[ai][bj][m][n] * alpha;
+                        const f32x4 o = pre[m][bj][n] + acc[ai][bj][m][n] * alpha;
                         *(f32x4*)(h + off) = o;
                         u32x2 w; w.x = pk_bf16(o[0], o[1]); w.y = pk_bf16(o[2], o[3]); *(u32x2*)(hb + off) = w;
                         sq += (o[0] * o[0] + o[1] * o[1]) + (o[2] * o[2] + o[3] * o[3]);
                     }
                 sq += __shfl_xor(sq, 16); sq += __shfl_xor(sq, 32);
-                if (fq == 0) ssq[(unsigned)(row * 16 + u.pn * 4 + wc)] = sq;
-                asm volatile("" ::: "memory");
-            }
+                if (fq == 0) part[(ai * HALF + wr * 64 + m * 16 + fr) * 4 + wc] = sq;
+            }
+            asm volatile("" ::: "memory");
+        }
+        asm volatile("s_waitcnt lgkmcnt(0)" ::: "memory"); __builtin_amdgcn_s_barrier(); asm volatile("" ::: "memory");
+        const int t = wid * 64 + lane;
+        if (t < 256) { const f32x4 p4 = *(const PG8_LAS f32x4*)(part + t * 4); ssq[(unsigned)((u.pm * BM + t) * 4 + u.pn)] = (p4[0] + p4[1]) + (p4[2] + p4[3]); }
+        asm volatile("s_waitcnt lgkmcnt(0)" ::: "memory"); __builtin_amdgcn_s_barrier(); asm volatile("" ::: "memory");
     }
 };
 }
@@ -355,7 +364,7 @@
 #pragma unroll
             for (int j = 0; j < 4; ++j) { const f32x4 v = xr[64 * j]; s += (v[0] * v[0] + v[1] * v[1]) + (v[2] * v[2] + v[3] * v[3]); u32x2 w; w.x = pk_bf16(v[0], v[1]); w.y = pk_bf16(v[2], v[3]); o[64 * j] = w; }
             s = wave_sum(s);
-            if (lane < 16) ssq[(size_t)row * 16 + lane] = lane == 0 ? s : 0.f;
+            if (lane < 4) ssq[(size_t)row * 4 + lane] = lane == 0 ? s : 0.f;
         }
     }
     __syncthreads();
@@ -554,7 +563,7 @@
         }
     }
 }
-__device__ __forceinline__ void hg_scan(unsigned char* ws, int tid) {
+__device__ __forceinline__ void hg_scan(unsigned char* ws, int tid, bool dummy = false) {
     bf16* S = (bf16*)(ws + WS_HB); const float* DC = (const float*)(ws + WS_DC);
     for (int gt = blockIdx.x * 512 + tid; gt < 131072; gt += gridDim.x * 512) {
         const int bh = gt >> 13, e = (gt & 8191) * 2, d = e & 127;
@@ -572,7 +581,7 @@
             }
 #pragma unroll
             for (int j = 0; j < 16; ++j) {
-                p[(size_t)(16 * cb + j) * 8192] = pk_bf16(s0, s1);
+                if (!dummy || s0 == 12345.678f) p[(size_t)(16 * cb + j) * 8192] = pk_bf16(s0, s1);
                 s0 = dv[j][0] * s0 + bflo(sv[j]); s1 = dv[j][1] * s1 + bfhi(sv[j]);
             }
             if (cb < 3) {
@@ -582,7 +591,7 @@
         }
     }
 }
-__device__ __forceinline__ void hg_step3(unsigned char* ws, const float* onorm, int item, LAS unsigned char* lds, int tid, int wave, int lane) {
+__device__ __forceinline__ void hg_step3(unsigned char* ws, const float* onorm, int item, LAS unsigned char* lds, int tid, int wave, int lane, bool scratch_out = false) {
     asm volatile("" : "+v"(tid)); lane = tid & 63;
     const int ch = item & 63, bh = item >> 6, h = bh & 3, b = bh >> 2, tok0 = b * SEQ + ch * 64;
     const bf16* P = (const bf16*)(ws + WS_P); bf16* MIX = (bf16*)(ws + WS_MIX); const bf16* S = (const bf16*)(ws + WS_HB) + (size_t)item * 16384;
@@ -613,17 +622,21 @@
         const u32x2 g = *(const u32x2*)(P + (size_t)tok * PW + PC_HG + h * 128 + v);
         const float r0 = o[q][0] * rs * on[0] * siluf_(bflo(g.x)), r1 = o[q][1] * rs * on[1] * siluf_(bfhi(g.x)), r2 = o[q][2] * rs * on[2] * siluf_(bflo(g.y)), r3 = o[q][3] * rs * on[3] * siluf_(bfhi(g.y));
         u32x2 w; w.x = pk_bf16(r0, r1); w.y = pk_bf16(r2, r3);
-        *(u32x2*)(MIX + (size_t)tok * DM + 512 + h * 128 + v) = w;
+        if (scratch_out) *(u32x2*)((bf16*)(ws + WS_F) + (size_t)tok * (FW * 2) + h * 128 + v) = w;
+        else *(u32x2*)(MIX + (size_t)tok * DM + 512 + h * 128 + v) = w;
     }
 }
 
 template <int MODE>
-__device__ __forceinline__ void nsa_scores(f32x16& p0, f32x16& p1, const LAS unsigned char* Kt, const bf16* qptr, int lane) {
+__device__ __forceinline__ void nsa_scores(f32x16& p0, f32x16& p1, const LAS unsigned char* Kt, const bf16* qptr, int lane, float base, float sl2) {
+    constexpr float STR = (MODE == 0) ? 16.f : 1.f;
     bf16x8 qf[4];
 #pragma unroll
     for (int ks = 0; ks < 4; ++ks) qf[ks] = *(const bf16x8*)(qptr + 16 * ks);
     const LAS unsigned char* kb = Kt + (lane & 31) * 144 + (lane >> 5) * 16;
-    p0 = (f32x16){0.f, 0.f, 0.f, 0.f, 0.f, 0.f, 0.f, 0.f, 0.f, 0.f, 0.f, 0.f, 0.f, 0.f, 0.f, 0.f}; p1 = p0;
+    const float b1 = base + sl2 * (32.f * STR);
+#pragma unroll
+    for (int r = 0; r < 16; ++r) { const float c = (float)((r & 3) + 8 * (r >> 2)) * STR; p0[r] = sl2 * c + base; p1[r] = sl2 * c + b1; }
 #pragma unroll
     for (int ks = 0; ks < 4; ++ks) {
         const bf16x8 a0 = *(const LAS bf16x8*)(kb + ks * 32), a1 = *(const LAS bf16x8*)(kb + 32 * 144 + ks * 32);
@@ -631,34 +644,32 @@
     }
 }
 template <int MODE>
-__device__ __forceinline__ void nsa_bias(f32x16& p0, f32x16& p1, float d0, float sl2, bool blk_ok) {
+__device__ __forceinline__ void nsa_mask(f32x16& p0, f32x16& p1, float d0) {
     constexpr float STR = (MODE == 0) ? 16.f : 1.f;
 #pragma unroll
     for (int r = 0; r < 16; ++r) {
         const float c0 = (float)((r & 3) + 8 * (r >> 2)) * STR, c1 = c0 + 32.f * STR;
-        const float dist0 = d0 - c0, dist1 = d0 - c1;
-        bool v0 = dist0 >= 0.f, v1 = dist1 >= 0.f;
-        if (MODE == 1) { v0 = v0 && blk_ok; v1 = v1 && blk_ok; }
-        if (MODE == 2) { v0 = v0 && dist0 < 512.f; v1 = v1 && dist1 < 512.f; }
-        p0[r] = v0 ? p0[r] * LOG2E - sl2 * dist0 : NEGB;
-        p1[r] = v1 ? p1[r] * LOG2E - sl2 * dist1 : NEGB;
+        bool v0 = d0 >= c0, v1 = d0 >= c1;
+        if (MODE == 2) { v0 = v0 && (d0 - c0) < 512.f; v1 = v1 && (d0 - c1) < 512.f; }
+        p0[r] = v0 ? p0[r] : -INFINITY; p1[r] = v1 ? p1[r] : -INFINITY;
     }
 }
 __device__ __forceinline__ void nsa_softmax_pv(f32x16& p0, f32x16& p1, const LAS unsigned char* Vt, int vpitch, float& m, float& l, f32x16 (&oT)[2], int lane) {
-    float mx = NEGB;
-#pragma unroll
-    for (int r = 0; r < 16; ++r) mx = fmaxf(mx, fmaxf(p0[r], p1[r]));
+    float mx = fmaxf(p0[0], p1[0]);
+#pragma unroll
+    for (int r = 1; r < 16; ++r) mx = fmaxf(mx, fmaxf(p0[r], p1[r]));
     mx = fmaxf(mx, __shfl_xor(mx, 32));
-    const float mn = fmaxf(m, mx), alpha = fexp2(m - mn); m = mn;
+    const float mn = fmaxf(m, mx);
+    if (__any(mn != m)) {
+        const float alpha = fexp2(m - mn); l *= alpha;
+#pragma unroll
+        for (int r = 0; r < 16; ++r) { oT[0][r] *= alpha; oT[1][r] *= alpha; }
+        m = mn;
+    }
     float ps = 0.f;
 #pragma unroll
-    for (int r = 0; r < 16; ++r) {
-        const float e0 = p0[r] > -1e29f ? fexp2(p0[r] - mn) : 0.f, e1 = p1[r] > -1e29f ? fexp2(p1[r] - mn) : 0.f;
-        p0[r] = e0; p1[r] = e1; ps += e0 + e1;
-    }
-    l = l * alpha + ps;
-#pragma unroll
-    for (int r = 0; r < 16; ++r) { oT[0][r] *= alpha; oT[1][r] *= alpha; }
+    for (int r = 0; r < 16; ++r) { p0[r] = fexp2(p0[r] - mn); p1[r] = fexp2(p1[r] - mn); ps += p0[r] + p1[r]; }
+    l += ps;
     const int hi = lane >> 5;
     const LAS unsigned char* vb = Vt + (lane & 31) * vpitch + hi * 8;
 #pragma unroll
@@ -691,7 +702,7 @@
 }
 
 template <int MODE>
-__device__ __forceinline__ void nsa_branch(const bf16* P, unsigned long long blocks, int b, int g, int qpos, float sl2, unsigned long long mymask, const bf16* qf,
+__device__ __forceinline__ void nsa_branch(const bf16* P, unsigned long long blocks, int b, int g, int qt, int qpos, float sl2, unsigned long long mymask, const bf16* qf,
                                            LAS unsigned char* lds, int tid, int lane, float& m, float& l, f32x16 (&oT)[2]) {
     const int kcol = (MODE == 1 ? PC_KS : PC_KW) + g * 64, vcol = (MODE == 1 ? PC_VS : PC_VW) + g * 64;
     u32x4 kr, vr; int it = 0;
@@ -705,9 +716,10 @@
         if (blocks) { j = __builtin_ctzll(blocks); nsa_load_kv(P, b * SEQ + 64 * j, kcol, vcol, tid, kr, vr); }
         __syncthreads();
         f32x16 p0, p1;
-        nsa_scores<MODE>(p0, p1, Kt, qf, lane);
         const float d0 = (float)(qpos - 64 * jc - 4 * (lane >> 5));
-        nsa_bias<MODE>(p0, p1, d0, sl2, (mymask >> jc) & 1ull);
+        const bool ok = (MODE == 2) || ((mymask >> jc) & 1ull);
+        nsa_scores<MODE>(p0, p1, Kt, qf, lane, ok ? -sl2 * d0 : -INFINITY, sl2);
+        if (jc == qt || (MODE == 2 && jc == qt - 8)) nsa_mask<MODE>(p0, p1, d0);
         nsa_softmax_pv(p0, p1, Vt, 144, m, l, oT, lane);
         ++it;
     }
@@ -739,6 +751,7 @@
     const float g0 = sigmoidf_(F[(size_t)tok * FW + FC_GATE + head * 3 + 0]), g1 = sigmoidf_(F[(size_t)tok * FW + FC_GATE + head * 3 + 1]), g2 = sigmoidf_(F[(size_t)tok * FW + FC_GATE + head * 3 + 2]);
     f32x16 outa[2];
     __syncthreads();
+    const int cmin = (s0 - 31) >> 4;
     const int cmax = (s0 + 32) >> 4, nblk = (cmax >> 6) + 1 > 4 ? 4 : (cmax >> 6) + 1;
     {
         float m = NEGB, l = 0.f; f32x16 oT[2];
@@ -746,9 +759,9 @@
         for (int r = 0; r < 16; ++r) { oT[0][r] = 0.f; oT[1][r] = 0.f; }
         for (int blk = 0; blk < nblk; ++blk) {
             f32x16 p0, p1;
-            nsa_scores<0>(p0, p1, KC + blk * 64 * 144, qf, lane);
             const float d0 = (float)(qpos - 31 - 16 * (64 * blk + 4 * hi));
-            nsa_bias<0>(p0, p1, d0, sl2, true);
+            nsa_scores<0>(p0, p1, KC + blk * 64 * 144, qf, lane, -sl2 * d0, sl2);
+            if (64 * blk + 63 > cmin) nsa_mask<0>(p0, p1, d0);
             nsa_softmax_pv(p0, p1, VCT + blk * 128, 528, m, l, oT, lane);
         }
         l += __shfl_xor(l, 32);
@@ -758,16 +771,16 @@
         LAS unsigned* prow = PSLC + ((wave >> 2) * 32 + (lane & 31)) * 64;
         for (int blk = 0; blk < nblk; ++blk) {
             f32x16 p0, p1;
-            nsa_scores<0>(p0, p1, KC + blk * 64 * 144, qf, lane);
             const float d0 = (float)(qpos - 31 - 16 * (64 * blk + 4 * hi));
-            nsa_bias<0>(p0, p1, d0, sl2, true);
+            nsa_scores<0>(p0, p1, KC + blk * 64 * 144, qf, lane, -sl2 * d0, sl2);
+            if (64 * blk + 63 > cmin) nsa_mask<0>(p0, p1, d0);
 #pragma unroll
             for (int t2 = 0; t2 < 2; ++t2)
 #pragma unroll
                 for (int gq = 0; gq < 4; ++gq) {
                     const f32x16& pp = t2 ? p1 : p0; float e[4];
 #pragma unroll
-                    for (int i = 0; i < 4; ++i) { const float s = pp[4 * gq + i]; e[i] = s > -1e29f ? fexp2(s - m) * il : 0.f; }
+                    for (int i = 0; i < 4; ++i) e[i] = fexp2(pp[4 * gq + i] - m) * il;
                     const float a = 2.0f * ((e[0] + e[1]) + e[2]) + e[3], c = e[3];
                     const int jb = 16 * blk + 8 * t2 + 2 * gq + hi;
                     if (a > 0.f) atomicAdd((unsigned*)(prow + jb), (unsigned)(a * 268435456.0f + 0.5f));
@@ -802,7 +815,7 @@
         float m = NEGB, l = 0.f; f32x16 oT[2];
 #pragma unroll
         for (int r = 0; r < 16; ++r) { oT[0][r] = 0.f; oT[1][r] = 0.f; }
-        nsa_branch<1>(P, ublocks, b, g, qpos, sl2, mymask, qf, lds, tid, lane, m, l, oT);
+        nsa_branch<1>(P, ublocks, b, g, qt, qpos, sl2, mymask, qf, lds, tid, lane, m, l, oT);
         l += __shfl_xor(l, 32);
         const float sc = l > 0.f ? g1 / l : 0.f;
 #pragma unroll
@@ -816,7 +829,7 @@
         const int jlo = qt >= 8 ? qt - 8 : 0;
         const unsigned long long upto = (qt >= 63) ? ~0ull : ((2ull << qt) - 1ull);
         const unsigned long long wblocks = upto & ~((1ull << jlo) - 1ull);
-        nsa_branch<2>(P, wblocks, b, g, qpos, sl2, 0ull, qf, lds, tid, lane, m, l, oT);
+        nsa_branch<2>(P, wblocks, b, g, qt, qpos, sl2, 0ull, qf, lds, tid, lane, m, l, oT);
         l += __shfl_xor(l, 32);
         const float sc = l > 0.f ? g2 / l : 0.f;
 #pragma unroll
@@ -933,6 +946,7 @@
         PH_BEGIN
             pg8::Gemm g{launder(Pb), launder((const bf16*)(ws + W_DN1)), T, DM, FFP}; pg8::StaticOrder S; S.init(T, DM, gridDim.x, blockIdx.x);
             pg8::EpiRES E{layer == 0 ? A.in[0] : H, H, HB, SSQ, 0.5f};
+            for (int rp = 0; rp < (((PROBE_REP & 256) && layer == 0) ? 3 : 1); ++rp)
             pg8::gemm_phase<pg8::EpiRES, pg8::StaticOrder, false, true>(lds, g, S, E);
         PH_END
         PH_BEGIN
@@ -949,7 +963,7 @@
             for (int it = blockIdx.x; it < 1024; it += gridDim.x) hg_step1(ws, it, lds, tid, wave, lane);
             }
         PH_END
-        PH_BEGIN hg_scan(ws, tid); PH_END
+        PH_BEGIN if (PROBE_REP & 1024) hg_scan(ws, tid, true); hg_scan(ws, tid); PH_END
         PH_BEGIN
             for (int rp = 0; rp < ((PROBE_REP & 8) ? 2 : 1); ++rp)
             for (int t = blockIdx.x; t < 256; t += gridDim.x) {
@@ -957,6 +971,7 @@
 #pragma unroll 1
                 for (int rep = 0; rep < 2; ++rep) nsa_tile(ws, bg >> 1, bg & 1, rep ? 63 - qa : qa, lds, tid, wave, lane);
             }
+            if (PROBE_REP & 512) { for (int it = blockIdx.x; it < 1024; it += gridDim.x) hg_step3(ws, A.in[13] + layer * 128, it, lds, tid, wave, lane, true); }
             for (int it = blockIdx.x; it < 1024; it += gridDim.x) hg_step3(ws, A.in[13] + layer * 128, it, lds, tid, wave, lane);
         PH_END
         PH_BEGIN
```

After: 2.499 ms. -5.2%, faster.
